# Kernel optimization log

Hardware: AMD Instinct MI355X
Metric: run time of the kernel (lower is better)

The kernel has to match this reference:

```python
"""Hybrid diffusion / flow-matching backbone: DEPTH layers of one trunk with two parallel head groups per layer.

Group A is a chunked spatial-gating token MLP (gMLP style); group B is a bidirectional chunked gated linear attention (GLA). Both read the same adaLN-modulated, RMS-normalised input, and their outputs are concatenated into one output projection. The channel mixer is a dense SwiGLU FFN. Sandwich RMSNorm (pre and post) surrounds every sub-layer, and an adaLN gate scales each residual update. Context tokens form an un-noised prefix that runs through the same weights, modulated by c_ctx.

Inputs:
  x      (BATCH, SEQ, D_MODEL)      latent tokens, raster order over a GRID_W-wide grid
  c      (BATCH, D_MODEL)           per-sample conditioning vector
  ctx    (BATCH, CTX_LEN, D_MODEL)  context token sequence
  c_ctx  (D_MODEL,)                 learned conditioning vector for context tokens
  per-layer weights stacked along a leading DEPTH axis
Output: (BATCH, SEQ, D_MODEL) latent stream.
"""
import jax, jax.numpy as jnp
from jax import lax

D_MODEL = 2048
BATCH = 4
SEQ = 4096
DEPTH = 4

GRID_W = 64
CTX_LEN = 256
CHUNK = 128
ROWS_PER_CHUNK = CHUNK // GRID_W
MIX_W = D_MODEL
A_WIDTH = MIX_W // 2
A_HEADS = 8
A_HEAD_DIM = A_WIDTH // A_HEADS
B_WIDTH = MIX_W - A_WIDTH
B_HEADS = 4
B_DV = B_WIDTH // B_HEADS
B_DK = B_DV // 2
B_KEY_W = B_HEADS * B_DK
GATE_RANK = 16
GATE_TAU = 16.0
FFN_HIDDEN = -(-8 * D_MODEL // (3 * 256)) * 256
P_IN = 2 * A_WIDTH + 2 * B_KEY_W + 2 * B_WIDTH + 2 * GATE_RANK
EPS = 1e-6


def rms_norm(x, g):
    xf = x.astype(jnp.float32)
    y = xf * lax.rsqrt(jnp.mean(xf * xf, axis=-1, keepdims=True) + EPS)
    return (y * g.astype(jnp.float32)).astype(x.dtype)


def layer_norm(x, g, b):
    xf = x.astype(jnp.float32)
    mu = jnp.mean(xf, axis=-1, keepdims=True)
    var = jnp.mean(jnp.square(xf - mu), axis=-1, keepdims=True)
    y = (xf - mu) * lax.rsqrt(var + EPS)
    return (y * g.astype(jnp.float32) + b.astype(jnp.float32)).astype(x.dtype)


def modulate(h, shift, scale):
    return h * (1 + scale) + shift


def split_proj(p):
    sizes = (A_WIDTH, A_WIDTH, B_KEY_W, B_KEY_W, B_WIDTH, B_WIDTH, GATE_RANK, GATE_RANK)
    out, start = [], 0
    for s in sizes:
        out.append(p[..., start:start + s])
        start += s
    return out


def spatial_gating(u, v, ln_g, ln_b, w_s, b_s, n_chunks):
    bsz, length, _ = u.shape
    u = jax.nn.gelu(u).reshape(bsz, n_chunks, CHUNK, A_HEADS, A_HEAD_DIM)
    v = jax.nn.gelu(v).reshape(bsz, length, A_HEADS, A_HEAD_DIM)
    v = layer_norm(v, ln_g.reshape(A_HEADS, A_HEAD_DIM), ln_b.reshape(A_HEADS, A_HEAD_DIM))
    v = v.reshape(bsz, n_chunks, CHUNK, A_HEADS, A_HEAD_DIM)
    mixed = jnp.einsum('hij,bnjhd->bnihd', w_s, v) + b_s.T[None, None, :, :, None]
    return (u * mixed).reshape(bsz, length, A_WIDTH)


def gla_prep(q, k, v, d_f, d_b, wd2_f, bd_f, wd2_b, bd_b):
    bsz, length, _ = q.shape
    def heads(t, d):
        return t.astype(jnp.float32).reshape(bsz, length, B_HEADS, d)
    q = heads(q, B_DK) * (B_DK ** -0.5)
    k = heads(k, B_DK)
    v = heads(v, B_DV)
    la_f = heads(jax.nn.log_sigmoid((d_f @ wd2_f + bd_f).astype(jnp.float32)) / GATE_TAU, B_DK)
    la_b = heads(jax.nn.log_sigmoid((d_b @ wd2_b + bd_b).astype(jnp.float32)) / GATE_TAU, B_DK)
    return q, k, v, la_f, la_b


def gla_scan(q, k, v, log_a, s0):
    bsz, length, nh, _ = q.shape
    n = length // CHUNK
    def to_chunks(t):
        return t.reshape(bsz, n, CHUNK, nh, t.shape[-1]).transpose(1, 0, 3, 2, 4)
    tri = jnp.tril(jnp.ones((CHUNK, CHUNK), dtype=bool))[None, None, :, :, None]
    def step(s, inp):
        qc, kc, vc, gc = inp
        b = jnp.cumsum(gc, axis=2)
        b_last = b[:, :, -1:, :]
        rel = jnp.where(tri, b[:, :, :, None, :] - b[:, :, None, :, :], -jnp.inf)
        scores = jnp.einsum('bhid,bhjd,bhijd->bhij', qc, kc, jnp.exp(rel))
        o = jnp.einsum('bhij,bhje->bhie', scores, vc) + jnp.einsum('bhid,bhde->bhie', qc * jnp.exp(b), s)
        s = jnp.exp(b_last[:, :, 0, :, None]) * s + jnp.einsum('bhjd,bhje->bhde', kc * jnp.exp(b_last - b), vc)
        return s, o
    s_fin, o = lax.scan(step, s0, (to_chunks(q), to_chunks(k), to_chunks(v), to_chunks(log_a)))
    o = o.transpose(1, 0, 3, 2, 4).reshape(bsz, length, nh, -1)
    return o, s_fin


def bidir_gla(px, pc):
    qx, kx, vx, fx, bx = px
    qc, kc, vc, fc, bc = pc
    s0 = jnp.zeros((qx.shape[0], B_HEADS, B_DK, B_DV), jnp.float32)
    flip = lambda t: jnp.flip(t, axis=1)
    oc_f, sc_f = gla_scan(qc, kc, vc, fc, s0)
    ox_f, _ = gla_scan(qx, kx, vx, fx, sc_f)
    oc_b, sc_b = gla_scan(flip(qc), flip(kc), flip(vc), flip(bc), s0)
    ox_b, _ = gla_scan(flip(qx), flip(kx), flip(vx), flip(bx), sc_b)
    return ox_f + flip(ox_b), oc_f + flip(oc_b)


def gla_out(o, g, out_g):
    bsz, length = o.shape[:2]
    y = o * lax.rsqrt(jnp.mean(o * o, axis=-1, keepdims=True) + EPS) * out_g.astype(jnp.float32).reshape(B_HEADS, B_DV)
    return y.reshape(bsz, length, B_WIDTH).astype(g.dtype) * jax.nn.silu(g)


def swiglu(h, w_in, w_out):
    a, b = jnp.split(h @ w_in, 2, axis=-1)
    return (jax.nn.silu(a) * b) @ w_out


def trunk_layer(x, xc, c_act, cc_act, w_mod, b_mod, g_pre_mix, g_post_mix, g_pre_ffn, g_post_ffn, w_in, ln_g, ln_b, w_s, b_s, wd2_f, bd_f, wd2_b, bd_b, out_g, w_out, w_ffn_in, w_ffn_out, rows, update_ctx):
    mod_x = jnp.split((c_act @ w_mod + b_mod)[:, None, :], 6, axis=-1)
    mod_c = jnp.split(cc_act @ w_mod + b_mod, 6, axis=-1)
    hx = modulate(rms_norm(x, g_pre_mix), mod_x[0], mod_x[1])
    hc = modulate(rms_norm(xc, g_pre_mix), mod_c[0], mod_c[1])
    ux, vx, qx, kx, vvx, gx, dfx, dbx = split_proj(hx @ w_in)
    uc, vc, qc, kc, vvc, gc, dfc, dbc = split_proj(hc @ w_in)
    gla_x, gla_c = bidir_gla(gla_prep(qx, kx, vvx, dfx, dbx, wd2_f, bd_f, wd2_b, bd_b),
                             gla_prep(qc, kc, vvc, dfc, dbc, wd2_f, bd_f, wd2_b, bd_b))
    a_x = spatial_gating(ux, vx, ln_g, ln_b, w_s, b_s, rows // ROWS_PER_CHUNK)
    y_x = jnp.concatenate([a_x, gla_out(gla_x, gx, out_g)], axis=-1) @ w_out
    x = x + mod_x[2] * rms_norm(y_x, g_post_mix)
    f_x = swiglu(modulate(rms_norm(x, g_pre_ffn), mod_x[3], mod_x[4]), w_ffn_in, w_ffn_out)
    x = x + mod_x[5] * rms_norm(f_x, g_post_ffn)
    if update_ctx:
        a_c = spatial_gating(uc, vc, ln_g, ln_b, w_s, b_s, xc.shape[1] // CHUNK)
        y_c = jnp.concatenate([a_c, gla_out(gla_c, gc, out_g)], axis=-1) @ w_out
        xc = xc + mod_c[2] * rms_norm(y_c, g_post_mix)
        f_c = swiglu(modulate(rms_norm(xc, g_pre_ffn), mod_c[3], mod_c[4]), w_ffn_in, w_ffn_out)
        xc = xc + mod_c[5] * rms_norm(f_c, g_post_ffn)
    return x, xc


def setup_inputs(seed: int = 0) -> dict:
    key = jax.random.key(seed)
    ks = iter(jax.random.split(key, 32))
    f32 = jnp.float32
    def nrm(shape, scale=1.0):
        return jax.random.normal(next(ks), shape, f32) * scale
    def gain(shape):
        return 1.0 + nrm(shape, 0.05)
    L = DEPTH
    return {
        'x': nrm((BATCH, SEQ, D_MODEL)),
        'c': nrm((BATCH, D_MODEL)),
        'ctx': nrm((BATCH, CTX_LEN, D_MODEL)),
        'c_ctx': nrm((D_MODEL,)),
        'w_mod': nrm((L, D_MODEL, 6 * D_MODEL), 0.5 * D_MODEL ** -0.5),
        'b_mod': nrm((L, 6 * D_MODEL), 0.01),
        'g_pre_mix': gain((L, D_MODEL)),
        'g_post_mix': gain((L, D_MODEL)),
        'g_pre_ffn': gain((L, D_MODEL)),
        'g_post_ffn': gain((L, D_MODEL)),
        'w_in': nrm((L, D_MODEL, P_IN), D_MODEL ** -0.5),
        'gmlp_ln_g': gain((L, A_WIDTH)),
        'gmlp_ln_b': nrm((L, A_WIDTH), 0.01),
        'gmlp_ws': nrm((L, A_HEADS, CHUNK, CHUNK), CHUNK ** -0.5),
        'gmlp_bs': gain((L, A_HEADS, CHUNK)),
        'gla_wd2_fwd': nrm((L, GATE_RANK, B_KEY_W), GATE_RANK ** -0.5),
        'gla_bd_fwd': nrm((L, B_KEY_W), 0.1),
        'gla_wd2_bwd': nrm((L, GATE_RANK, B_KEY_W), GATE_RANK ** -0.5),
        'gla_bd_bwd': nrm((L, B_KEY_W), 0.1),
        'gla_out_g': gain((L, B_WIDTH)),
        'w_out': nrm((L, MIX_W, D_MODEL), MIX_W ** -0.5),
        'w_ffn_in': nrm((L, D_MODEL, 2 * FFN_HIDDEN), D_MODEL ** -0.5),
        'w_ffn_out': nrm((L, FFN_HIDDEN, D_MODEL), FFN_HIDDEN ** -0.5),
    }


def reference(x, c, ctx, c_ctx, w_mod, b_mod, g_pre_mix, g_post_mix, g_pre_ffn, g_post_ffn, w_in, gmlp_ln_g, gmlp_ln_b, gmlp_ws, gmlp_bs, gla_wd2_fwd, gla_bd_fwd, gla_wd2_bwd, gla_bd_bwd, gla_out_g, w_out, w_ffn_in, w_ffn_out):
    rows = x.shape[1] // GRID_W
    c_act = jax.nn.silu(c)
    cc_act = jax.nn.silu(c_ctx)
    xc = ctx
    for i in range(DEPTH):
        x, xc = trunk_layer(x, xc, c_act, cc_act, w_mod[i], b_mod[i], g_pre_mix[i], g_post_mix[i], g_pre_ffn[i], g_post_ffn[i], w_in[i], gmlp_ln_g[i], gmlp_ln_b[i], gmlp_ws[i], gmlp_bs[i], gla_wd2_fwd[i], gla_bd_fwd[i], gla_wd2_bwd[i], gla_bd_bwd[i], gla_out_g[i], w_out[i], w_ffn_in[i], w_ffn_out[i], rows, i < DEPTH - 1)
    return x
```

## Files before the change

### kernel.hip

```cpp
#include <hip/hip_runtime.h>
#include <cstdio>
#include <cstdint>
namespace pg8 {
#define PG8_LAS __attribute__((address_space(3)))
typedef unsigned short bf16_t;
typedef short bf16x8 __attribute__((ext_vector_type(8)));
typedef float f32x4 __attribute__((ext_vector_type(4)));
typedef unsigned u32x4 __attribute__((ext_vector_type(4)));
constexpr int BM = 256, BK = 64, HALF = 128, HTB = HALF * BK * 2  , STAGE_BYTES = 8 * HTB, NXCD = 8, WGM = 8;

__host__ __device__ __forceinline__ int lds_byte(int r, int c) { const int st = (r >> 4) * 2 + (c >> 5), rr = r & 15, cc = c & 31, ob = rr * 64 + cc * 2; return st * 1024 + (ob ^ (((ob >> 9) & 1) << 5)); }
__host__ __device__ __forceinline__ void stage_rc(int b, int& R, int& C) { const int st = b / 1024, sb = b % 1024, swz = sb ^ (((sb >> 9) & 1) << 5); R = (st >> 1) * 16 + swz / 64; C = (st & 1) * 32 + (swz % 64) / 2; }
__host__ __device__ __forceinline__ int perm32(int rho) { const int n = rho >> 4, i = rho & 15; return 8 * (i >> 2) + 4 * n + (i & 3); }

struct Unit { int pm, pn; };
struct Gemm { const bf16_t* A; const bf16_t* Bt; int M, N, K, pad; };

struct StaticOrder {
    int nM, nN, nwg, G, c;
    __host__ __device__ void init(int M, int N, int G_, int c_) { nM = M / BM; nN = N / BM; nwg = nM * nN; G = G_; c = c_; }
    __host__ __device__ bool next(int i, Unit& u) const {
        const long L = (long)i * G + c; if (L >= nwg) return false;
        int wgid = (int)L; { const int q = nwg / NXCD, r = nwg % NXCD, xcd = wgid % NXCD, off = wgid / NXCD; wgid = (xcd < r ? xcd * (q + 1) : r * (q + 1) + (xcd - r) * q) + off; }
        const int nig = WGM * nN, gid = wgid / nig, fm = gid * WGM, gsz = (nM - fm) < WGM ? (nM - fm) : WGM;
        u.pm = fm + ((wgid % nig) % gsz); u.pn = (wgid % nig) / gsz; return true;
    }
    __device__ __forceinline__ void a_ready(const Unit&) const {}
    __device__ __forceinline__ void done(const Unit&) const {}
};


__device__ __forceinline__ unsigned cvt_pk_bf16(float lo, float hi) { unsigned r; asm volatile("v_cvt_pk_bf16_f32 %0, %1, %2" : "=v"(r) : "v"(lo), "v"(hi)); return r; }
__device__ __forceinline__ float fast_sigmoid(float x) { return __builtin_amdgcn_rcpf(1.0f + __builtin_amdgcn_exp2f(-1.4426950408889634f * x)); }
__device__ __forceinline__ float gelu_tanh(float x) { const float y = 1.5957691216057308f * (x + 0.044715f * x * x * x); return x * fast_sigmoid(y); }
__device__ __forceinline__ float silu_f(float x) { return x * fast_sigmoid(x); }

struct EpiF32 {
    static constexpr bool PERM = false, AFTER_DRAIN = false;
    float* C; int ldc; int pad;
    __device__ __forceinline__ void operator()(const f32x4 (&acc)[2][2][4][2], const Unit& u, int wr, int wc, int fr, int fq) const {
        const int row0 = u.pm * BM + wr * 64 + fr, col0 = u.pn * BM + wc * 32 + 4 * fq;
#pragma unroll
        for (int ai = 0; ai < 2; ++ai)
#pragma unroll
            for (int m = 0; m < 4; ++m) { float* rowp = C + (size_t)(row0 + ai * HALF + m * 16) * ldc + col0;
#pragma unroll
                for (int bj = 0; bj < 2; ++bj)
#pragma unroll
                    for (int n = 0; n < 2; ++n) *(f32x4*)(rowp + bj * HALF + n * 16) = acc[ai][bj][m][n]; }
    }
};
struct EpiProj {
    static constexpr bool PERM = true, AFTER_DRAIN = false;
    bf16_t* O; int ldc; int ngelu;
    __device__ __forceinline__ void operator()(const f32x4 (&acc)[2][2][4][2], const Unit& u, int wr, int wc, int fr, int fq) const {
        const int row0 = u.pm * BM + wr * 64 + fr, col0 = u.pn * BM + wc * 32 + 8 * fq;
        const bool act = u.pn < ngelu;
#pragma unroll
        for (int ai = 0; ai < 2; ++ai)
#pragma unroll
            for (int m = 0; m < 4; ++m) { bf16_t* rowp = O + (size_t)(row0 + ai * HALF + m * 16) * ldc + col0;
#pragma unroll
                for (int bj = 0; bj < 2; ++bj) { f32x4 v0 = acc[ai][bj][m][0], v1 = acc[ai][bj][m][1];
                    if (act) {
#pragma unroll
                        for (int j = 0; j < 4; ++j) { v0[j] = gelu_tanh(v0[j]); v1[j] = gelu_tanh(v1[j]); } }
                    u32x4 w; w.x = cvt_pk_bf16(v0[0], v0[1]); w.y = cvt_pk_bf16(v0[2], v0[3]); w.z = cvt_pk_bf16(v1[0], v1[1]); w.w = cvt_pk_bf16(v1[2], v1[3]);
                    *(u32x4*)(rowp + bj * HALF) = w; } }
    }
};
struct EpiSwiglu {
    static constexpr bool PERM = true, AFTER_DRAIN = false;
    bf16_t* O; int ldc; int pad;
    __device__ __forceinline__ void operator()(const f32x4 (&acc)[2][2][4][2], const Unit& u, int wr, int wc, int fr, int fq) const {
        const int row0 = u.pm * BM + wr * 64 + fr, col0 = u.pn * HALF + wc * 32 + 8 * fq;
#pragma unroll
        for (int ai = 0; ai < 2; ++ai)
#pragma unroll
            for (int m = 0; m < 4; ++m) { bf16_t* rowp = O + (size_t)(row0 + ai * HALF + m * 16) * ldc + col0;
                f32x4 h0, h1;
#pragma unroll
                for (int j = 0; j < 4; ++j) { h0[j] = silu_f(acc[ai][0][m][0][j]) * acc[ai][1][m][0][j]; h1[j] = silu_f(acc[ai][0][m][1][j]) * acc[ai][1][m][1][j]; }
                u32x4 w; w.x = cvt_pk_bf16(h0[0], h0[1]); w.y = cvt_pk_bf16(h0[2], h0[3]); w.z = cvt_pk_bf16(h1[0], h1[1]); w.w = cvt_pk_bf16(h1[2], h1[3]);
                *(u32x4*)rowp = w; }
    }
};

template <class Epi, class Sched, bool ALIGN_EPI = false, bool SP2 = false>
__device__ __forceinline__ void gemm_phase(PG8_LAS unsigned char* lds, const Gemm g, const Sched& S, const Epi& E) {
    int tid_o = threadIdx.x; asm volatile("" : "+v"(tid_o));
    const int tid = tid_o, wid = __builtin_amdgcn_readfirstlane(tid >> 6), lane = tid & 63, wr = wid >> 2, wc = wid & 3, fr = lane & 15, fq = lane >> 4;
    const int K = g.K, nt = K / BK;
    unsigned voffA[2], voffB[2];
#pragma unroll
    for (int i = 0; i < 2; ++i) { int R, C; stage_rc(tid * 16 + i * 8192, R, C); const int Rb = Epi::PERM ? ((R & ~31) + perm32(R & 31)) : R;
        voffA[i] = (unsigned)(R * K + C) * 2u; voffB[i] = (unsigned)(Rb * K + C) * 2u; }
    const size_t kstep = (size_t)(BK * 2);
    const size_t hstep = (size_t)HALF * K * 2;
    const size_t tstep = 2 * hstep;
    const unsigned ldsw = (unsigned)wid * 1024u;
    const int aoff = lds_byte(wr * 64 + fr, fq * 8), boff = lds_byte(wc * 32 + fr, fq * 8);
#define PG8_SA(b, h) (((b) * 2 + (h)) * HTB)
#define PG8_SB(b, h) ((4 + (b) * 2 + (h)) * HTB)
#define PG8_STAGE(bufoff, gbase, voff) do { _Pragma("unroll") for (int _i = 0; _i < 2; ++_i) \
        __builtin_amdgcn_global_load_lds((const unsigned*)((const char*)(gbase) + (voff)[_i]), (PG8_LAS unsigned*)(lds + (bufoff) + ldsw + _i * 8192), 16, 0, 0); } while (0)
#define PG8_LDA(dst, b, h) do { _Pragma("unroll") for (int m = 0; m < 4; ++m) _Pragma("unroll") for (int k = 0; k < 2; ++k) dst[m][k] = *(const PG8_LAS bf16x8*)(lds + PG8_SA(b, h) + aoff + m * 2048 + k * 1024); } while (0)
#define PG8_LDB(dst, b, h) do { _Pragma("unroll") for (int n = 0; n < 2; ++n) _Pragma("unroll") for (int k = 0; k < 2; ++k) dst[n][k] = *(const PG8_LAS bf16x8*)(lds + PG8_SB(b, h) + boff + n * 2048 + k * 1024); } while (0)
#define PG8_MMA(ai, bj, At, Bt) do { __builtin_amdgcn_s_setprio(1); _Pragma("unroll") for (int m = 0; m < 4; ++m) _Pragma("unroll") for (int n = 0; n < 2; ++n) _Pragma("unroll") for (int k = 0; k < 2; ++k) \
        acc[ai][bj][m][n] = __builtin_amdgcn_mfma_f32_16x16x32_bf16(Bt[n][k], At[m][k], acc[ai][bj][m][n], 0, 0, 0); __builtin_amdgcn_s_setprio(0); } while (0)
#define PG8_WAIT_V(n) asm volatile("s_waitcnt vmcnt(" #n ")" ::: "memory")
#define PG8_WAIT_L(n) asm volatile("s_waitcnt lgkmcnt(" #n ")" ::: "memory")
#define PG8_BAR __builtin_amdgcn_s_barrier()
#define PG8_SCHED __builtin_amdgcn_sched_barrier(0)
    Unit cur, nxt; int ui = 0;
    if (!S.next(0, cur)) return;
    f32x4 acc[2][2][4][2];
#pragma unroll
    for (int a = 0; a < 2; ++a)
#pragma unroll
        for (int b = 0; b < 2; ++b)
#pragma unroll
            for (int m = 0; m < 4; ++m)
#pragma unroll
                for (int n = 0; n < 2; ++n) acc[a][b][m][n] = (f32x4){0.f, 0.f, 0.f, 0.f};
    bf16x8 At[4][2], B0[2][2], B1[2][2];
    const char* cA = (const char*)g.A + (size_t)cur.pm * tstep; const char* cB = (const char*)g.Bt + (size_t)cur.pn * tstep;
    S.a_ready(cur);
    if constexpr (SP2) {
        PG8_STAGE(PG8_SB(0, 0), cB, voffB); PG8_STAGE(PG8_SB(0, 1), cB + hstep, voffB); PG8_STAGE(PG8_SA(0, 0), cA, voffA); PG8_STAGE(PG8_SA(0, 1), cA + hstep, voffA);
        if (wr == 1) PG8_BAR;
        PG8_WAIT_V(2); PG8_BAR;
        PG8_STAGE(PG8_SB(1, 0), cB + kstep, voffB); PG8_STAGE(PG8_SA(1, 0), cA + kstep, voffA); PG8_STAGE(PG8_SB(1, 1), cB + hstep + kstep, voffB);
        PG8_WAIT_V(6); PG8_BAR;
    } else {
        PG8_STAGE(PG8_SB(0, 0), cB, voffB); PG8_STAGE(PG8_SA(0, 0), cA, voffA); PG8_STAGE(PG8_SB(0, 1), cB + hstep, voffB); PG8_STAGE(PG8_SA(0, 1), cA + hstep, voffA);
        if (wr == 1) PG8_BAR;
        PG8_WAIT_V(4); PG8_BAR;
        PG8_STAGE(PG8_SB(1, 0), cB + kstep, voffB); PG8_STAGE(PG8_SA(1, 0), cA + kstep, voffA); PG8_STAGE(PG8_SB(1, 1), cB + hstep + kstep, voffB);
        PG8_WAIT_V(6); PG8_BAR;
    }
    for (;;) {
        const bool has_next = S.next(ui + 1, nxt);
        const char* nA = has_next ? (const char*)g.A + (size_t)nxt.pm * tstep : cA; const char* nB = has_next ? (const char*)g.Bt + (size_t)nxt.pn * tstep : cB;
        for (int t = 0; t < nt; t += 2) {
            const bool last = (t == nt - 2);
            const char* a1 = cA + (size_t)(t + 1) * kstep;
            const char* a2 = last ? nA : cA + (size_t)(t + 2) * kstep; const char* b2 = last ? nB : cB + (size_t)(t + 2) * kstep;
            const char* a3 = a2 + kstep; const char* b3 = b2 + kstep;
            if (last && has_next) S.a_ready(nxt);
            if constexpr (SP2) {
            PG8_LDB(B0, 0, 0); PG8_LDB(B1, 0, 1); PG8_SCHED; PG8_LDA(At, 0, 0); PG8_STAGE(PG8_SA(1, 1), a1 + hstep, voffA);
            PG8_WAIT_V(8); PG8_WAIT_L(0); PG8_BAR; PG8_MMA(0, 0, At, B0); PG8_MMA(0, 1, At, B1); PG8_BAR; PG8_SCHED;
            PG8_LDA(At, 0, 1); PG8_STAGE(PG8_SB(0, 0), b2, voffB); PG8_STAGE(PG8_SB(0, 1), b2 + hstep, voffB); PG8_STAGE(PG8_SA(0, 0), a2, voffA);
            PG8_WAIT_V(8); PG8_WAIT_L(0); PG8_BAR; PG8_MMA(1, 0, At, B0); PG8_MMA(1, 1, At, B1); PG8_BAR; PG8_SCHED;
            PG8_LDB(B0, 1, 0); PG8_LDB(B1, 1, 1); PG8_SCHED; PG8_LDA(At, 1, 0); PG8_STAGE(PG8_SA(0, 1), a2 + hstep, voffA);
            PG8_WAIT_V(8); PG8_WAIT_L(0); PG8_BAR; PG8_MMA(0, 0, At, B0); PG8_MMA(0, 1, At, B1); PG8_BAR; PG8_SCHED;
            PG8_LDA(At, 1, 1); PG8_STAGE(PG8_SB(1, 0), b3, voffB); PG8_STAGE(PG8_SB(1, 1), b3 + hstep, voffB); PG8_STAGE(PG8_SA(1, 0), a3, voffA);
            PG8_WAIT_V(8); PG8_WAIT_L(0); PG8_BAR; PG8_MMA(1, 0, At, B0); PG8_MMA(1, 1, At, B1); PG8_BAR; PG8_SCHED;
            } else {
            PG8_LDB(B0, 0, 0); PG8_SCHED; PG8_LDA(At, 0, 0); PG8_STAGE(PG8_SA(1, 1), a1 + hstep, voffA);
            PG8_WAIT_L(8); PG8_BAR; PG8_WAIT_L(0); PG8_MMA(0, 0, At, B0); PG8_BAR; PG8_SCHED;
            PG8_LDB(B1, 0, 1); PG8_STAGE(PG8_SB(0, 0), b2, voffB);
            PG8_BAR; PG8_WAIT_L(0); PG8_MMA(0, 1, At, B1); PG8_BAR;
            PG8_LDA(At, 0, 1); PG8_STAGE(PG8_SA(0, 0), a2, voffA);
            PG8_BAR; PG8_WAIT_L(0); PG8_MMA(1, 0, At, B0); PG8_BAR; PG8_SCHED;
            PG8_STAGE(PG8_SB(0, 1), b2 + hstep, voffB);
            PG8_WAIT_V(6); PG8_BAR; PG8_MMA(1, 1, At, B1); PG8_BAR;
            PG8_LDB(B0, 1, 0); PG8_SCHED; PG8_LDA(At, 1, 0); PG8_STAGE(PG8_SA(0, 1), a2 + hstep, voffA);
            PG8_WAIT_L(8); PG8_BAR; PG8_WAIT_L(0); PG8_MMA(0, 0, At, B0); PG8_BAR; PG8_SCHED;
            PG8_LDB(B1, 1, 1); PG8_STAGE(PG8_SB(1, 0), b3, voffB);
            PG8_BAR; PG8_WAIT_L(0); PG8_MMA(0, 1, At, B1); PG8_BAR;
            PG8_LDA(At, 1, 1); PG8_STAGE(PG8_SA(1, 0), a3, voffA);
            PG8_BAR; PG8_WAIT_L(0); PG8_MMA(1, 0, At, B0); PG8_BAR; PG8_SCHED;
            PG8_STAGE(PG8_SB(1, 1), b3 + hstep, voffB);
            PG8_WAIT_V(6); PG8_BAR; PG8_MMA(1, 1, At, B1); PG8_BAR;
            }
        }
        if constexpr (ALIGN_EPI) { if (wr == 0) PG8_BAR; }
        if constexpr (!Epi::AFTER_DRAIN) { E(acc, cur, wr, wc, fr, fq); S.done(cur); }
        if (!has_next) break;
#pragma unroll
        for (int a = 0; a < 2; ++a)
#pragma unroll
            for (int b = 0; b < 2; ++b)
#pragma unroll
                for (int m = 0; m < 4; ++m)
#pragma unroll
                    for (int n = 0; n < 2; ++n) acc[a][b][m][n] = (f32x4){0.f, 0.f, 0.f, 0.f};
        cur = nxt; cA = nA; cB = nB; ++ui;
        if constexpr (ALIGN_EPI) { if (wr == 1) PG8_BAR; }
    }
    PG8_WAIT_V(0);
    if constexpr (!ALIGN_EPI) { if (wr == 0) PG8_BAR; }
    PG8_BAR;
    if constexpr (Epi::AFTER_DRAIN) { E.fused(acc, cur, wr, wc, fr, fq, lds, wid, lane); S.done(cur); }
#undef PG8_SA
#undef PG8_SB
#undef PG8_STAGE
#undef PG8_LDA
#undef PG8_LDB
#undef PG8_MMA
#undef PG8_WAIT_V
#undef PG8_WAIT_L
#undef PG8_BAR
#undef PG8_SCHED
}
}
#define XB_TMO      128
#define XB_XCNT(j)  (256  + 64 * (j))
#define XB_XSUB(j)  (1280 + 64 * (j))
#define XB_XGEN(j)  (2304 + 64 * (j))
#define XB_TOP      3328
#define XB_TOPGEN   3392
#define XCD_BAR_WORDS 3456
#define XB_SPIN_CAP (1u << 18)
#define LAS __attribute__((address_space(3)))

__device__ __forceinline__ unsigned xb_ld(unsigned* p)              { return __hip_atomic_load(p, __ATOMIC_RELAXED, __HIP_MEMORY_SCOPE_AGENT); }
__device__ __forceinline__ unsigned xb_add(unsigned* p, unsigned v) { return __hip_atomic_fetch_add(p, v, __ATOMIC_RELAXED, __HIP_MEMORY_SCOPE_AGENT); }
__device__ __forceinline__ unsigned xb_xcc_id() { return (unsigned)__builtin_amdgcn_s_getreg((3 << 11) | 20) & 0xFu; }
#define XB_SPIN(cond, bar) do { unsigned _sp = 0; while (cond) { __builtin_amdgcn_s_sleep(1); \
    if ((++_sp & 255u) == 0u) { if (xb_ld(&(bar)[XB_TMO])) break; if (_sp > XB_SPIN_CAP) { atomicAdd(&(bar)[XB_TMO], 1u); break; } } } } while (0)

struct XcdBarrier {
    unsigned* bar; unsigned x;
    volatile LAS unsigned* st;
};

__device__ __forceinline__ XcdBarrier xcd_barrier_post(unsigned* bar, volatile LAS unsigned* st) {
    XcdBarrier b; b.bar = bar; b.x = xb_xcc_id(); b.st = st;
    if (threadIdx.x == 0) (void)xb_add(&bar[XB_XCNT(b.x)], 1u);
    return b;
}
__device__ __forceinline__ void xcd_barrier_complete(unsigned* bar, unsigned x, unsigned& nloc, unsigned& nx) {
    const unsigned G = gridDim.x * gridDim.y * gridDim.z;
    unsigned sum, cnt, mine, sp = 0u;
    for (;;) {
        sum = 0u; cnt = 0u; mine = 0u;
#pragma unroll
        for (unsigned j = 0; j < 16; ++j) { const unsigned c = xb_ld(&bar[XB_XCNT(j)]); sum += c; cnt += (c > 0u) ? 1u : 0u; mine = (j == x) ? c : mine; }
        if (sum == G) break;
        __builtin_amdgcn_s_sleep(1);
        if ((++sp & 255u) == 0u) { if (xb_ld(&bar[XB_TMO])) break; if (sp > XB_SPIN_CAP) { atomicAdd(&bar[XB_TMO], 1u); break; } }
    }
    nloc = mine > 0u ? mine : 1u; nx = cnt > 0u ? cnt : 1u;
}

__device__ __forceinline__ void xcd_barrier(const XcdBarrier& b) {
    asm volatile("s_waitcnt vmcnt(0)" ::: "memory");
    __syncthreads();
    if (threadIdx.x == 0) {
        unsigned* bar = b.bar;
        __builtin_amdgcn_s_waitcnt(0);
        unsigned nloc = b.st[0], nx = b.st[1];
        if (nloc == 0u) { xcd_barrier_complete(bar, b.x, nloc, nx); b.st[0] = nloc; b.st[1] = nx; }
        const unsigned old = xb_add(&bar[XB_XSUB(b.x)], 1u);
        const unsigned gen = old / nloc;
        if (old + 1u == (gen + 1u) * nloc) {
            __builtin_amdgcn_fence(__ATOMIC_RELEASE, "agent");
            asm volatile("s_waitcnt vmcnt(0)" ::: "memory");
            const unsigned og = xb_add(&bar[XB_TOP], 1u);
            const unsigned tg = og / nx;
            if (og + 1u == (tg + 1u) * nx) xb_add(&bar[XB_TOPGEN], 1u);
            else XB_SPIN(xb_ld(&bar[XB_TOPGEN]) == tg, bar);
            __builtin_amdgcn_fence(__ATOMIC_ACQUIRE, "agent");
            xb_add(&bar[XB_XGEN(b.x)], 1u);
            asm volatile("s_waitcnt vmcnt(0)" ::: "memory");
        } else {
            XB_SPIN(xb_ld(&bar[XB_XGEN(b.x)]) == gen, bar);
            __builtin_amdgcn_fence(__ATOMIC_ACQUIRE, "agent");
            asm volatile("s_waitcnt vmcnt(0)" ::: "memory");
        }
    }
    __syncthreads();
}

typedef unsigned short bf16;
typedef float f32x4 __attribute__((ext_vector_type(4)));
typedef unsigned u32x4 __attribute__((ext_vector_type(4)));
typedef unsigned u32x2 __attribute__((ext_vector_type(2)));
constexpr int D = 2048, NB = 4, SEQ = 4096, NL = 4, CTX = 256, CH = 128;
constexpr int MX = NB * SEQ, MC = NB * CTX, M = MX + MC;
constexpr int PIN = 5152, NP = 5376, FF = 5632, NMOD = 6 * D;
constexpr int C_U = 0, C_V = 1024, C_Q = 2048, C_K = 2560, C_VV = 3072, C_G = 4096, C_DF = 5120, C_DB = 5136;
constexpr int NCHUNK = M / CH;
constexpr float EPS = 1e-6f;
constexpr size_t MiB = 1u << 20;
constexpr size_t WS_CTL = 0, WS_MOD = 1 * MiB, ZERO_BYTES = 2 * MiB, WS_WIN = 2 * MiB, WS_WOUT = WS_WIN + 84 * MiB, WS_WFI = WS_WOUT + 32 * MiB, WS_WFO = WS_WFI + 176 * MiB,
                 WS_X = WS_WFO + 88 * MiB, WS_H = WS_X + 136 * MiB, WS_P = WS_H + 68 * MiB, WS_CAT = WS_P + 179 * MiB, WS_Y = WS_CAT + 68 * MiB, WS_HID = WS_Y + 136 * MiB,
                 WS_DS = WS_HID + 187 * MiB, WS_SP = WS_DS + 136 * MiB, WS_DEC = WS_SP + 68 * MiB, WS_WSB = WS_DEC + 1 * MiB, WS_END = WS_WSB + 1 * MiB;
static_assert((size_t)NL * NP * D * 2 <= 84 * MiB && (size_t)NL * 2 * FF * D * 2 <= 176 * MiB && (size_t)NL * D * FF * 2 <= 88 * MiB && (size_t)M * NP * 2 <= 179 * MiB && (size_t)M * FF * 2 <= 187 * MiB, "ws map");
constexpr int CW_BAR = 4096;
constexpr int LDS_BYTES = 163840, MISC_OFF = LDS_BYTES - 256;

__device__ __forceinline__ float bf2f(bf16 b) { return __uint_as_float(((unsigned)b) << 16); }
__device__ __forceinline__ unsigned f2bf(float f) { unsigned u = __float_as_uint(f); return (u + 0x7fffu + ((u >> 16) & 1u)) >> 16; }
__device__ __forceinline__ unsigned pk2(float lo, float hi) { return f2bf(lo) | (f2bf(hi) << 16); }
__device__ __forceinline__ float wave_sum(float v) {
#pragma unroll
    for (int o = 1; o < 64; o <<= 1) v += __shfl_xor(v, o);
    return v;
}
__device__ __forceinline__ float sigmoid_acc(float x) { return 1.0f / (1.0f + __expf(-x)); }
__device__ __forceinline__ float silu_acc(float x) { return x * sigmoid_acc(x); }
__device__ __forceinline__ float log_sigmoid(float z) { return fminf(z, 0.f) - log1pf(__expf(-fabsf(z))); }
__device__ __forceinline__ int mod_row(int row) { return row < MX ? row / SEQ : NB; }
#define LDS_WAIT() asm volatile("s_waitcnt lgkmcnt(0)" ::: "memory")


__device__ __forceinline__ int map_col(int mode, int r) {
    if (mode == 0) return r;
    if (mode == 1) return r < PIN ? r : -1;
    const int pn = r >> 8, rr = r & 255; return rr < 128 ? pn * 128 + rr : FF + pn * 128 + (rr - 128);
}
__device__ __forceinline__ void transpose_item(const float* W, int K, int Nsrc, bf16* T, int n0, int c0, int k0, LAS float* scr, int lane) {
    if (c0 >= 0) {
#pragma unroll 8
        for (int i = 0; i < 32; ++i) { const int kk = 2 * i + (lane >> 5); scr[kk * 33 + (lane & 31)] = W[(size_t)(k0 + kk) * Nsrc + c0 + (lane & 31)]; }
    } else {
#pragma unroll 8
        for (int i = 0; i < 32; ++i) { const int kk = 2 * i + (lane >> 5); scr[kk * 33 + (lane & 31)] = 0.f; }
    }
    LDS_WAIT(); asm volatile("" ::: "memory");
    const int c = lane & 7;
#pragma unroll
    for (int j = 0; j < 4; ++j) { const int n = (lane >> 3) + 8 * j; const LAS float* s = scr + (8 * c) * 33 + n;
        u32x4 o; o.x = pk2(s[0 * 33], s[1 * 33]); o.y = pk2(s[2 * 33], s[3 * 33]); o.z = pk2(s[4 * 33], s[5 * 33]); o.w = pk2(s[6 * 33], s[7 * 33]);
        *(u32x4*)(T + (size_t)(n0 + n) * K + k0 + 8 * c) = o; }
    LDS_WAIT(); asm volatile("" ::: "memory");
}
__device__ __forceinline__ void conv_matrix(const float* W, bf16* T, int K, int Nsrc, int Ndst, int mode, int& it0, int gw, int ngw, LAS float* scr, int lane) {
    const int nblk = Ndst / 32, per_layer = (K / 64) * nblk, total = NL * per_layer;
    int first = ((gw - it0) % ngw + ngw) % ngw;
    for (int it = first; it < total; it += ngw) {
        const int l = it / per_layer, r = it % per_layer, kb = r / nblk, nb = r % nblk;
        transpose_item(W + (size_t)l * K * Nsrc, K, Nsrc, T + (size_t)l * Ndst * K, 32 * nb, map_col(mode, 32 * nb), 64 * kb, scr, lane);
    }
    it0 += total;
}
struct RowArgs { const float* xin_x; const float* xin_c; const float* Y; float* X; float* out; bf16* H; const float* modA; const float* modB; const float* gA; const float* gB; int mode; int write_h; int to_out; int pad; };
__device__ __forceinline__ void row_pass(const RowArgs& a, int row, int lane) {
    const int mr = mod_row(row);
    const float* xsrc = (a.mode == 2 || a.xin_x == nullptr) ? a.X + (size_t)row * D : (row < MX ? a.xin_x + (size_t)row * D : a.xin_c + (size_t)(row - MX) * D);
    f32x4 x[8];
#pragma unroll
    for (int j = 0; j < 8; ++j) x[j] = *(const f32x4*)(xsrc + 4 * lane + 256 * j);
    if (a.mode != 0) {
        const float* yr = a.Y + (size_t)row * D; const float* mg = a.modA + (size_t)mr * NMOD + (a.mode == 1 ? 2 : 5) * D;
        f32x4 y[8]; float ss = 0.f;
#pragma unroll
        for (int j = 0; j < 8; ++j) { y[j] = *(const f32x4*)(yr + 4 * lane + 256 * j); ss += (y[j][0] * y[j][0] + y[j][1] * y[j][1]) + (y[j][2] * y[j][2] + y[j][3] * y[j][3]); }
        const float rstd = rsqrtf(wave_sum(ss) * (1.f / D) + EPS);
#pragma unroll
        for (int j = 0; j < 8; ++j) { const f32x4 g = *(const f32x4*)(a.gA + 4 * lane + 256 * j), mm = *(const f32x4*)(mg + 4 * lane + 256 * j); x[j] = x[j] + mm * (y[j] * rstd * g); }
        float* dst = (a.to_out && row < MX) ? a.out + (size_t)row * D : a.X + (size_t)row * D;
        if (!(a.to_out && row >= MX)) {
#pragma unroll
            for (int j = 0; j < 8; ++j) *(f32x4*)(dst + 4 * lane + 256 * j) = x[j]; }
    }
    if (a.write_h) {
        float ss = 0.f;
#pragma unroll
        for (int j = 0; j < 8; ++j) ss += (x[j][0] * x[j][0] + x[j][1] * x[j][1]) + (x[j][2] * x[j][2] + x[j][3] * x[j][3]);
        const float rstd = rsqrtf(wave_sum(ss) * (1.f / D) + EPS);
        const float* msh = (a.mode == 1 ? a.modA + (size_t)mr * NMOD + 3 * D : a.modB + (size_t)mr * NMOD);
        const float* msc = msh + D;
        bf16* hr = a.H + (size_t)row * D;
#pragma unroll
        for (int j = 0; j < 8; ++j) { const f32x4 g = *(const f32x4*)(a.gB + 4 * lane + 256 * j), sh = *(const f32x4*)(msh + 4 * lane + 256 * j), sc = *(const f32x4*)(msc + 4 * lane + 256 * j);
            const f32x4 h = (x[j] * rstd * g) * (sc + 1.0f) + sh; u32x2 w; w.x = pk2(h[0], h[1]); w.y = pk2(h[2], h[3]); *(u32x2*)(hr + 4 * lane + 256 * j) = w; }
    }
}

__device__ __forceinline__ void gmlp_unit_simple(const bf16* P, bf16* CAT, const float* ln_g, const float* ln_b, const float* ws, const float* bs, int cid, int h, LAS float* vln, int tid) {
    { const int j = tid >> 2, qd = tid & 3; const bf16* vp = P + (size_t)(cid * CH + j) * NP + C_V + h * 128 + qd * 32;
      float v[32]; float s = 0.f;
#pragma unroll
      for (int i = 0; i < 4; ++i) { const u32x4 w = *(const u32x4*)(vp + 8 * i);
#pragma unroll
          for (int e = 0; e < 4; ++e) { v[8 * i + 2 * e] = __uint_as_float(w[e] << 16); v[8 * i + 2 * e + 1] = __uint_as_float(w[e] & 0xffff0000u); } }
#pragma unroll
      for (int i = 0; i < 32; ++i) s += v[i];
      s += __shfl_xor(s, 1); s += __shfl_xor(s, 2); const float mu = s * (1.f / 128.f); float q = 0.f;
#pragma unroll
      for (int i = 0; i < 32; ++i) { v[i] -= mu; q += v[i] * v[i]; }
      q += __shfl_xor(q, 1); q += __shfl_xor(q, 2); const float rstd = rsqrtf(q * (1.f / 128.f) + EPS);
#pragma unroll
      for (int i = 0; i < 32; ++i) { const int d = qd * 32 + i; vln[j * CH + d] = v[i] * rstd * ln_g[h * 128 + d] + ln_b[h * 128 + d]; } }
    __syncthreads();
    const int d = tid & 127, ig = __builtin_amdgcn_readfirstlane(tid >> 7);
    for (int ii = 0; ii < 32; ++ii) { const int i = ig * 32 + ii; const float* wr = ws + ((size_t)h * CH + i) * CH; float acc = 0.f;
#pragma unroll 16
        for (int j = 0; j < CH; ++j) acc += wr[j] * vln[j * CH + d];
        const size_t row = (size_t)cid * CH + i; const float u = bf2f(P[row * NP + C_U + h * 128 + d]);
        CAT[row * D + h * 128 + d] = (bf16)f2bf(u * (acc + bs[h * CH + i])); }
    __syncthreads();
}


typedef short bf16x8 __attribute__((ext_vector_type(8)));
typedef short s16x4 __attribute__((ext_vector_type(4)));
typedef short v4i16_t __attribute__((ext_vector_type(4)));
constexpr int PQ = 288, PV = 544;
constexpr int L_QT = 0, L_KT = 36864, L_ST = 0, L_V = 73728, L_DF = 143360, L_TOT = 151552;
__device__ __forceinline__ s16x4 tr_read(const LAS unsigned char* p) { return __builtin_bit_cast(s16x4, __builtin_amdgcn_ds_read_tr16_b64_v4i16((LAS v4i16_t*)p)); }
__device__ __forceinline__ bf16x8 cat8(s16x4 lo, s16x4 hi) { return (bf16x8){lo[0], lo[1], lo[2], lo[3], hi[0], hi[1], hi[2], hi[3]}; }
__device__ __forceinline__ float logsig_fast(float z) { return fminf(z, 0.f) - __logf(1.0f + __expf(-fabsf(z))); }
__device__ __forceinline__ f32x4 mfma16(bf16x8 a, bf16x8 b, f32x4 c) { return __builtin_amdgcn_mfma_f32_16x16x32_bf16(a, b, c, 0, 0, 0); }

__device__ __forceinline__ void load_v_tile(const bf16* P, int cid, int h, LAS unsigned char* V, int tid) {
#pragma unroll
    for (int i = 0; i < 8; ++i) { const int idx = tid + 512 * i, row = idx >> 5, ch = idx & 31;
        const u32x4 w = *(const u32x4*)(P + (size_t)(cid * CH + row) * NP + C_VV + h * 256 + ch * 8); *(LAS u32x4*)(V + row * PV + ch * 16) = w; }
}
template <int MODE> __device__ __forceinline__ void gla_prep(const bf16* P, const float* wd2, const float* bd, float* dec_out, int cid, int h, int dir, LAS unsigned char* lds, int tid) {
    LAS float* DF = (LAS float*)(lds + L_DF); LAS float* TOT = (LAS float*)(lds + L_TOT);
    LAS bf16* QT = (LAS bf16*)(lds + L_QT); LAS bf16* KT = (LAS bf16*)(lds + L_KT);
    asm volatile("" : "+v"(tid));
    const int d = tid & 127, seg = tid >> 7;
    { const int j = tid >> 2, r0 = (tid & 3) * 4; const u32x2 w = *(const u32x2*)(P + (size_t)(cid * CH + j) * NP + (dir ? C_DB : C_DF) + r0);
      const f32x4 f = {__uint_as_float(w.x << 16), __uint_as_float(w.x & 0xffff0000u), __uint_as_float(w.y << 16), __uint_as_float(w.y & 0xffff0000u)}; *(LAS f32x4*)(DF + j * 16 + r0) = f; }
    float wd[16];
#pragma unroll
    for (int r = 0; r < 16; ++r) wd[r] = wd2[r * 512 + h * 128 + d];
    const float bdv = bd[h * 128 + d];
    __syncthreads();
    float bl[32]; float run = 0.f;
#pragma unroll
    for (int jj = 0; jj < 32; ++jj) { const int pos = 32 * seg + jj, j = dir ? 127 - pos : pos; const LAS f32x4* dfp = (const LAS f32x4*)(DF + j * 16);
        const f32x4 a = dfp[0], b = dfp[1], c = dfp[2], e = dfp[3];
        float z = bdv;
        z += a[0] * wd[0]; z += a[1] * wd[1]; z += a[2] * wd[2]; z += a[3] * wd[3]; z += b[0] * wd[4]; z += b[1] * wd[5]; z += b[2] * wd[6]; z += b[3] * wd[7];
        z += c[0] * wd[8]; z += c[1] * wd[9]; z += c[2] * wd[10]; z += c[3] * wd[11]; z += e[0] * wd[12]; z += e[1] * wd[13]; z += e[2] * wd[14]; z += e[3] * wd[15];
        run += logsig_fast(z) * (1.f / 16.f); bl[jj] = run; }
    TOT[seg * 128 + d] = run;
    __syncthreads();
    float off = 0.f, tot = 0.f;
#pragma unroll
    for (int s = 0; s < 4; ++s) { const float t = TOT[s * 128 + d]; tot += t; off += (s < seg) ? t : 0.f; }
    if (MODE == 0) { if (seg == 0) dec_out[d] = __expf(tot); }
#pragma unroll
    for (int j8 = 0; j8 < 4; ++j8) {
        float kv[8], qv[8];
#pragma unroll
        for (int t = 0; t < 8; ++t) { const int pos = 32 * seg + 8 * j8 + t, j = dir ? 127 - pos : pos; const bf16* pr = P + (size_t)(cid * CH + j) * NP + h * 128 + d;
            kv[t] = bf2f(pr[C_K]); qv[t] = (MODE == 1) ? bf2f(pr[C_Q]) : 0.f; }
#pragma unroll
        for (int t = 0; t < 8; ++t) { const int jj = 8 * j8 + t, pos = 32 * seg + jj, j = dir ? 127 - pos : pos; const float b = bl[jj] + off;
            if (MODE == 0) { KT[j * (PQ / 2) + d] = (bf16)f2bf(kv[t] * __expf(tot - b)); }
            else { QT[j * (PQ / 2) + d] = (bf16)f2bf(qv[t] * 0.08838834764831845f * __expf(b)); KT[j * (PQ / 2) + d] = (bf16)f2bf(kv[t] * __expf(-b)); } }
        asm volatile("" ::: "memory");
    }
}
__device__ __forceinline__ void gla_g1_unit(const bf16* P, const float* wd2, const float* bd, float* DS, float* DEC, int cid, int h, int dir, LAS unsigned char* lds, int tid, int lane, int wave) {
    const int unit = (cid * 4 + h) * 2 + dir;
    asm volatile("" : "+v"(tid));
    load_v_tile(P, cid, h, lds + L_V, tid);
    gla_prep<0>(P, wd2, bd, DEC + (size_t)unit * 128, cid, h, dir, lds, tid);
    __syncthreads();
    int t2 = tid; asm volatile("" : "+v"(t2)); (void)lane;
    const int wdb = wave >> 1, we = wave & 1, g = (t2 >> 4) & 3, li = t2 & 15, q = li >> 2, p = li & 3;
    f32x4 acc[2][8];
#pragma unroll
    for (int dt = 0; dt < 2; ++dt)
#pragma unroll
        for (int et = 0; et < 8; ++et) acc[dt][et] = (f32x4){0.f, 0.f, 0.f, 0.f};
    const LAS unsigned char* KT = lds + L_KT; const LAS unsigned char* V = lds + L_V;
#pragma unroll
    for (int ks = 0; ks < 4; ++ks) { const int row = 32 * ks + 8 * g + q;
        bf16x8 X[2];
#pragma unroll
        for (int dt = 0; dt < 2; ++dt) X[dt] = cat8(tr_read(KT + row * PQ + (32 * wdb + 16 * dt + 4 * p) * 2), tr_read(KT + (row + 4) * PQ + (32 * wdb + 16 * dt + 4 * p) * 2));
#pragma unroll
        for (int et = 0; et < 8; ++et) { const bf16x8 Y = cat8(tr_read(V + row * PV + (128 * we + 16 * et + 4 * p) * 2), tr_read(V + (row + 4) * PV + (128 * we + 16 * et + 4 * p) * 2));
            acc[0][et] = mfma16(X[0], Y, acc[0][et]); acc[1][et] = mfma16(X[1], Y, acc[1][et]); } }
#pragma unroll
    for (int dt = 0; dt < 2; ++dt)
#pragma unroll
        for (int et = 0; et < 8; ++et) { const int e = 128 * we + 16 * et + li, d0 = 32 * wdb + 16 * dt + 4 * g; *(f32x4*)(DS + ((size_t)unit * 256 + e) * 128 + d0) = acc[dt][et]; }
    __syncthreads();
}
__device__ __forceinline__ int gla_chain_cid(int s, int b, int dir) { return dir ? (s < 2 ? 128 + 2 * b + (1 - s) : 32 * b + 31 - (s - 2)) : (s < 2 ? 128 + 2 * b + s : 32 * b + (s - 2)); }
__device__ __forceinline__ void gla_g2_item(const float* DS, const float* DEC, bf16* SP, int item) {
    const int chain = item >> 13, ed = item & 8191, b = chain >> 3, h = (chain >> 1) & 3, dir = chain & 1, e = ed >> 5, d0 = (ed & 31) * 4;
    f32x4 S = {0.f, 0.f, 0.f, 0.f};
#pragma unroll 2
    for (int s = 0; s < 34; ++s) { const int cid = gla_chain_cid(s, b, dir), unit = (cid * 4 + h) * 2 + dir; const size_t off = ((size_t)unit * 256 + e) * 128 + d0;
        const f32x4 dec = *(const f32x4*)(DEC + (size_t)unit * 128 + d0), ds = *(const f32x4*)(DS + off);
        u32x2 w; w.x = pk2(S[0], S[1]); w.y = pk2(S[2], S[3]); *(u32x2*)(SP + off) = w;
        S = dec * S + ds; }
}
__device__ __forceinline__ void gla_g3_unit(const bf16* P, const float* wd2f, const float* bdf, const float* wd2b, const float* bdb, const bf16* SP, const float* out_g, bf16* CAT,
                                            int cid, int h, LAS unsigned char* lds, int tid, int lane, int wave) {
    asm volatile("" : "+v"(tid));
    load_v_tile(P, cid, h, lds + L_V, tid);
    const int w = wave; (void)lane;
    const LAS unsigned char* QT = lds + L_QT; const LAS unsigned char* KT = lds + L_KT; LAS unsigned char* ST = lds + L_ST; const LAS unsigned char* V = lds + L_V;
    f32x4 o[16];
#pragma unroll
    for (int et = 0; et < 16; ++et) o[et] = (f32x4){0.f, 0.f, 0.f, 0.f};
#pragma unroll
    for (int dir = 0; dir < 2; ++dir) {
        const int unit = (cid * 4 + h) * 2 + dir;
        gla_prep<1>(P, dir ? wd2b : wd2f, dir ? bdb : bdf, nullptr, cid, h, dir, lds, tid);
        __syncthreads();
        int t2 = tid; asm volatile("" : "+v"(t2));
        const int g = (t2 >> 4) & 3, li = t2 & 15, q = li >> 2, p = li & 3;
        u32x4 sp[8];
#pragma unroll
        for (int i = 0; i < 8; ++i) sp[i] = *(const u32x4*)(SP + (size_t)unit * 32768 + (size_t)(tid + 512 * i) * 8);
        bf16x8 Yq[4];
#pragma unroll
        for (int ks = 0; ks < 4; ++ks) Yq[ks] = *(const LAS bf16x8*)(QT + (16 * w + li) * PQ + (32 * ks + 8 * g) * 2);
        bf16x8 Pf[4];
#pragma unroll
        for (int kp = 0; kp < 4; ++kp) {
            f32x4 s0 = {0.f, 0.f, 0.f, 0.f}, s1 = {0.f, 0.f, 0.f, 0.f};
            const int t0 = 2 * kp, t1 = 2 * kp + 1;
            const bool a0 = dir ? (t0 >= w) : (t0 <= w), a1 = dir ? (t1 >= w) : (t1 <= w);
            if (a0) {
#pragma unroll
                for (int ks = 0; ks < 4; ++ks) s0 = mfma16(*(const LAS bf16x8*)(KT + (16 * t0 + li) * PQ + (32 * ks + 8 * g) * 2), Yq[ks], s0); }
            if (a1) {
#pragma unroll
                for (int ks = 0; ks < 4; ++ks) s1 = mfma16(*(const LAS bf16x8*)(KT + (16 * t1 + li) * PQ + (32 * ks + 8 * g) * 2), Yq[ks], s1); }
            if (t0 == w) {
#pragma unroll
                for (int r = 0; r < 4; ++r) { const bool keep = dir ? (4 * g + r >= li) : (4 * g + r <= li); s0[r] = keep ? s0[r] : 0.f; } }
            if (t1 == w) {
#pragma unroll
                for (int r = 0; r < 4; ++r) { const bool keep = dir ? (4 * g + r >= li) : (4 * g + r <= li); s1[r] = keep ? s1[r] : 0.f; } }
            u32x4 pw; pw.x = pg8::cvt_pk_bf16(s0[0], s0[1]); pw.y = pg8::cvt_pk_bf16(s0[2], s0[3]); pw.z = pg8::cvt_pk_bf16(s1[0], s1[1]); pw.w = pg8::cvt_pk_bf16(s1[2], s1[3]);
            Pf[kp] = __builtin_bit_cast(bf16x8, pw);
        }
#pragma unroll
        for (int kp = 0; kp < 4; ++kp) {
            const bool act = dir ? (2 * kp + 1 >= w) : (2 * kp <= w);
            if (act) {
#pragma unroll
                for (int et = 0; et < 16; ++et) { const bf16x8 Xv = cat8(tr_read(V + (32 * kp + 4 * g + q) * PV + (16 * et + 4 * p) * 2), tr_read(V + (32 * kp + 16 + 4 * g + q) * PV + (16 * et + 4 * p) * 2));
                    o[et] = mfma16(Xv, Pf[kp], o[et]); } }
        }
        __syncthreads();
#pragma unroll
        for (int i = 0; i < 8; ++i) { const int idx = tid + 512 * i; *(LAS u32x4*)(ST + (idx >> 4) * PQ + (idx & 15) * 16) = sp[i]; }
        __syncthreads();
#pragma unroll
        for (int et = 0; et < 16; ++et)
#pragma unroll
            for (int ks = 0; ks < 4; ++ks) o[et] = mfma16(*(const LAS bf16x8*)(ST + (16 * et + li) * PQ + (32 * ks + 8 * g) * 2), Yq[ks], o[et]);
        __syncthreads();
    }
    int t3 = tid; asm volatile("" : "+v"(t3));
    const int g = (t3 >> 4) & 3, li = t3 & 15;
    float ss = 0.f;
#pragma unroll
    for (int et = 0; et < 16; ++et) ss += (o[et][0] * o[et][0] + o[et][1] * o[et][1]) + (o[et][2] * o[et][2] + o[et][3] * o[et][3]);
    ss += __shfl_xor(ss, 16); ss += __shfl_xor(ss, 32);
    const float rstd = rsqrtf(ss * (1.f / 256.f) + EPS);
    const size_t row = (size_t)cid * CH + 16 * w + li;
#pragma unroll
    for (int et = 0; et < 16; ++et) { const int e0 = h * 256 + 16 * et + 4 * g; const f32x4 gg = *(const f32x4*)(out_g + e0); const u32x2 gw = *(const u32x2*)(P + row * NP + C_G + e0);
        const float g0 = __uint_as_float(gw.x << 16), g1 = __uint_as_float(gw.x & 0xffff0000u), g2 = __uint_as_float(gw.y << 16), g3 = __uint_as_float(gw.y & 0xffff0000u);
        u32x2 ow; ow.x = pk2(o[et][0] * rstd * gg[0] * silu_acc(g0), o[et][1] * rstd * gg[1] * silu_acc(g1)); ow.y = pk2(o[et][2] * rstd * gg[2] * silu_acc(g2), o[et][3] * rstd * gg[3] * silu_acc(g3));
        *(u32x2*)(CAT + row * D + 1024 + e0) = ow; }
}

__device__ __forceinline__ void gmlp_unit_fast(const bf16* P, bf16* CAT, const float* ln_g, const float* ln_b, const bf16* WSB, const float* bs, int cid, int h, LAS unsigned char* lds, int tid, int wave) {
    asm volatile("" : "+v"(tid));
    LAS unsigned char* VL = lds;
    { const int j = tid >> 2, qd = tid & 3; const bf16* vp = P + (size_t)(cid * CH + j) * NP + C_V + h * 128 + qd * 32;
      float v[32]; float s = 0.f;
#pragma unroll
      for (int i = 0; i < 4; ++i) { const u32x4 w = *(const u32x4*)(vp + 8 * i);
#pragma unroll
          for (int e = 0; e < 4; ++e) { v[8 * i + 2 * e] = __uint_as_float(w[e] << 16); v[8 * i + 2 * e + 1] = __uint_as_float(w[e] & 0xffff0000u); } }
#pragma unroll
      for (int i = 0; i < 32; ++i) s += v[i];
      s += __shfl_xor(s, 1); s += __shfl_xor(s, 2); const float mu = s * (1.f / 128.f); float q = 0.f;
#pragma unroll
      for (int i = 0; i < 32; ++i) { v[i] -= mu; q += v[i] * v[i]; }
      q += __shfl_xor(q, 1); q += __shfl_xor(q, 2); const float rstd = rsqrtf(q * (1.f / 128.f) + EPS);
      const float* gp = ln_g + h * 128 + qd * 32; const float* bp = ln_b + h * 128 + qd * 32;
#pragma unroll
      for (int i = 0; i < 4; ++i) { const f32x4 g0 = *(const f32x4*)(gp + 8 * i), g1 = *(const f32x4*)(gp + 8 * i + 4), b0 = *(const f32x4*)(bp + 8 * i), b1 = *(const f32x4*)(bp + 8 * i + 4);
          u32x4 o; o.x = pk2(v[8 * i + 0] * rstd * g0[0] + b0[0], v[8 * i + 1] * rstd * g0[1] + b0[1]); o.y = pk2(v[8 * i + 2] * rstd * g0[2] + b0[2], v[8 * i + 3] * rstd * g0[3] + b0[3]);
          o.z = pk2(v[8 * i + 4] * rstd * g1[0] + b1[0], v[8 * i + 5] * rstd * g1[1] + b1[1]); o.w = pk2(v[8 * i + 6] * rstd * g1[2] + b1[2], v[8 * i + 7] * rstd * g1[3] + b1[3]);
          *(LAS u32x4*)(VL + j * PQ + (qd * 32 + 8 * i) * 2) = o; } }
    __syncthreads();
    int t2 = tid; asm volatile("" : "+v"(t2));
    const int g = (t2 >> 4) & 3, li = t2 & 15, q = li >> 2, p = li & 3, w = wave;
    bf16x8 Yw[4];
#pragma unroll
    for (int ks = 0; ks < 4; ++ks) Yw[ks] = *(const bf16x8*)(WSB + ((size_t)(h * CH + 16 * w + li)) * CH + 32 * ks + 8 * g);
    f32x4 acc[8];
#pragma unroll
    for (int dt = 0; dt < 8; ++dt) acc[dt] = (f32x4){0.f, 0.f, 0.f, 0.f};
#pragma unroll
    for (int ks = 0; ks < 4; ++ks)
#pragma unroll
        for (int dt = 0; dt < 8; ++dt) { const bf16x8 X = cat8(tr_read(VL + (32 * ks + 8 * g + q) * PQ + (16 * dt + 4 * p) * 2), tr_read(VL + (32 * ks + 8 * g + q + 4) * PQ + (16 * dt + 4 * p) * 2));
            acc[dt] = mfma16(X, Yw[ks], acc[dt]); }
    const size_t row = (size_t)cid * CH + 16 * w + li; const float bsv = bs[h * CH + 16 * w + li];
#pragma unroll
    for (int dt = 0; dt < 8; ++dt) { const int c0 = h * 128 + 16 * dt + 4 * g; const u32x2 uw = *(const u32x2*)(P + row * NP + C_U + c0);
        const float u0 = __uint_as_float(uw.x << 16), u1 = __uint_as_float(uw.x & 0xffff0000u), u2 = __uint_as_float(uw.y << 16), u3 = __uint_as_float(uw.y & 0xffff0000u);
        u32x2 ow; ow.x = pk2(u0 * (acc[dt][0] + bsv), u1 * (acc[dt][1] + bsv)); ow.y = pk2(u2 * (acc[dt][2] + bsv), u3 * (acc[dt][3] + bsv));
        *(u32x2*)(CAT + row * D + c0) = ow; }
    __syncthreads();
}

constexpr int NPH = 2 + 9 * NL;
struct Args { const float* in[23]; float* out; unsigned char* ws; int ph_lo, ph_hi, li, pad; };

#define IN(k) (lo <= (k) && (k) < hi)
#define PHASE_IDS() int tid = tid0; asm volatile("" : "+v"(tid)); const int lane = tid & 63, wave = __builtin_amdgcn_readfirstlane(tid >> 6), gw = bid * 8 + wave, ngw = G * 8; (void)lane; (void)gw; (void)ngw
#define SEAM(k) do { if (IN(k) && IN((k) + 1)) xcd_barrier(bar); } while (0)
template <int l> __device__ __forceinline__ void run_layer(const Args& a, LAS unsigned char* lds, const XcdBarrier& bar, int tid0, int G, int bid, int lo, int hi) {
    unsigned char* ws = a.ws;
    const float* x = a.in[0]; const float* ctx = a.in[2];
    const float* g_pre_mix = a.in[6]; const float* g_post_mix = a.in[7]; const float* g_pre_ffn = a.in[8]; const float* g_post_ffn = a.in[9];
    const float* ln_g = a.in[11]; const float* ln_b = a.in[12]; const float* gws = a.in[13]; const float* gbs = a.in[14];
    const float* wd2f = a.in[15]; const float* bdf = a.in[16]; const float* wd2b = a.in[17]; const float* bdb = a.in[18];
    const float* out_g = a.in[19];
    float* MOD = (float*)(ws + WS_MOD); bf16* WIN = (bf16*)(ws + WS_WIN); bf16* WOUT = (bf16*)(ws + WS_WOUT); bf16* WFI = (bf16*)(ws + WS_WFI); bf16* WFO = (bf16*)(ws + WS_WFO);
    float* X = (float*)(ws + WS_X); bf16* H = (bf16*)(ws + WS_H); bf16* P = (bf16*)(ws + WS_P); bf16* CAT = (bf16*)(ws + WS_CAT); float* Y = (float*)(ws + WS_Y); bf16* HID = (bf16*)(ws + WS_HID);
    float* DS = (float*)(ws + WS_DS); bf16* SP = (bf16*)(ws + WS_SP); float* DEC = (float*)(ws + WS_DEC); bf16* WSB = (bf16*)(ws + WS_WSB);
        const int pb = 2 + 9 * l;
        const float* modl = MOD + (size_t)l * 5 * NMOD;
        if (IN(pb + 0)) { pg8::Gemm g{H, WIN + (size_t)l * NP * D, M, NP, D}; pg8::StaticOrder S; S.init(M, NP, G, bid); pg8::EpiProj E{P, NP, 8};
            pg8::gemm_phase<pg8::EpiProj, pg8::StaticOrder, true, true>(lds, g, S, E); }
        SEAM(pb + 0);
        if (IN(pb + 1)) { PHASE_IDS();
            for (int u = bid; u < NCHUNK * 8; u += G)
                gmlp_unit_fast(P, CAT, ln_g + l * 1024, ln_b + l * 1024, WSB + (size_t)l * 8 * CH * CH, gbs + l * 8 * CH, u >> 3, u & 7, lds, tid, wave);
            for (int u = bid; u < NCHUNK * 8; u += G) { const int dir = u & 1, h = (u >> 1) & 3, cid = u >> 3;
                gla_g1_unit(P, (dir ? wd2b : wd2f) + l * 16 * 512, (dir ? bdb : bdf) + l * 512, DS, DEC, cid, h, dir, lds, tid, lane, wave); }
        }
        SEAM(pb + 1);
        if (IN(pb + 2)) { PHASE_IDS();
            for (int it = bid * 512 + tid; it < 32 * 8192; it += G * 512) gla_g2_item(DS, DEC, SP, it);
        }
        SEAM(pb + 2);
        if (IN(pb + 3)) { PHASE_IDS();
            for (int u = bid; u < NCHUNK * 4; u += G)
                gla_g3_unit(P, wd2f + l * 16 * 512, bdf + l * 512, wd2b + l * 16 * 512, bdb + l * 512, SP, out_g + l * 1024, CAT, u >> 2, u & 3, lds, tid, lane, wave);
        }
        SEAM(pb + 3);
        if (IN(pb + 4)) { pg8::Gemm g{CAT, WOUT + (size_t)l * D * D, M, D, D}; pg8::StaticOrder S; S.init(M, D, G, bid); pg8::EpiF32 E{Y, D};
            pg8::gemm_phase<pg8::EpiF32, pg8::StaticOrder, true, true>(lds, g, S, E); }
        SEAM(pb + 4);
        if (IN(pb + 5)) { PHASE_IDS();
            RowArgs r{}; r.xin_x = l == 0 ? x : nullptr; r.xin_c = l == 0 ? ctx : nullptr; r.Y = Y; r.X = X; r.H = H; r.modA = modl; r.gA = g_post_mix + l * D; r.gB = g_pre_ffn + l * D; r.mode = 1; r.write_h = 1;
            for (int row = gw; row < M; row += ngw) row_pass(r, row, lane);
        }
        SEAM(pb + 5);
        if (IN(pb + 6)) { pg8::Gemm g{H, WFI + (size_t)l * 2 * FF * D, M, 2 * FF, D}; pg8::StaticOrder S; S.init(M, 2 * FF, G, bid); pg8::EpiSwiglu E{HID, FF};
            pg8::gemm_phase<pg8::EpiSwiglu, pg8::StaticOrder, true, true>(lds, g, S, E); }
        SEAM(pb + 6);
        if (IN(pb + 7)) { pg8::Gemm g{HID, WFO + (size_t)l * D * FF, M, D, FF}; pg8::StaticOrder S; S.init(M, D, G, bid); pg8::EpiF32 E{Y, D};
            pg8::gemm_phase<pg8::EpiF32, pg8::StaticOrder, true, true>(lds, g, S, E); }
        SEAM(pb + 7);
        if (IN(pb + 8)) { PHASE_IDS();
            RowArgs r{}; r.Y = Y; r.X = X; r.out = a.out; r.H = H; r.modA = modl; r.modB = modl + 5 * NMOD; r.gA = g_post_ffn + l * D; r.gB = g_pre_mix + (l + 1 < NL ? l + 1 : l) * D; r.mode = 2; r.write_h = (l + 1 < NL); r.to_out = (l + 1 == NL);
            for (int row = gw; row < M; row += ngw) row_pass(r, row, lane);
        }
        SEAM(pb + 8);
}
__global__ void __launch_bounds__(512, 2) mega(Args a) {
    extern __shared__ __attribute__((aligned(16))) unsigned char lds_raw[];
    LAS unsigned char* lds = (LAS unsigned char*)lds_raw;
    const int tid0 = threadIdx.x;
    const int G = gridDim.x, bid = blockIdx.x;
    volatile LAS unsigned* MISC = (volatile LAS unsigned*)(lds + MISC_OFF);
    if (tid0 < 32) MISC[tid0] = 0u;
    __syncthreads();
    unsigned char* ws = a.ws;
    const int lo = a.ph_lo, hi = a.ph_hi;
    XcdBarrier bar; bar.bar = (unsigned*)(ws + WS_CTL) + CW_BAR + a.li * XCD_BAR_WORDS; bar.x = 0; bar.st = nullptr;
    if (hi - lo > 1) bar = xcd_barrier_post((unsigned*)(ws + WS_CTL) + CW_BAR + a.li * XCD_BAR_WORDS, MISC + 8);
    const float* x = a.in[0]; const float* c = a.in[1]; const float* ctx = a.in[2]; const float* cctx = a.in[3];
    const float* w_mod = a.in[4]; const float* b_mod = a.in[5];
    const float* g_pre_mix = a.in[6]; const float* g_post_mix = a.in[7]; const float* g_pre_ffn = a.in[8]; const float* g_post_ffn = a.in[9];
    const float* w_in = a.in[10]; const float* ln_g = a.in[11]; const float* ln_b = a.in[12]; const float* gws = a.in[13]; const float* gbs = a.in[14];
    const float* wd2f = a.in[15]; const float* bdf = a.in[16]; const float* wd2b = a.in[17]; const float* bdb = a.in[18];
    const float* out_g = a.in[19]; const float* w_out = a.in[20]; const float* w_fi = a.in[21]; const float* w_fo = a.in[22];
    float* MOD = (float*)(ws + WS_MOD); bf16* WIN = (bf16*)(ws + WS_WIN); bf16* WOUT = (bf16*)(ws + WS_WOUT); bf16* WFI = (bf16*)(ws + WS_WFI); bf16* WFO = (bf16*)(ws + WS_WFO);
    float* X = (float*)(ws + WS_X); bf16* H = (bf16*)(ws + WS_H); bf16* P = (bf16*)(ws + WS_P); bf16* CAT = (bf16*)(ws + WS_CAT); float* Y = (float*)(ws + WS_Y); bf16* HID = (bf16*)(ws + WS_HID);
    float* DS = (float*)(ws + WS_DS); bf16* SP = (bf16*)(ws + WS_SP); float* DEC = (float*)(ws + WS_DEC); bf16* WSB = (bf16*)(ws + WS_WSB);

    if (IN(0)) { PHASE_IDS();
        LAS float* act = (LAS float*)(lds + 8 * 8448);
        for (int i = tid; i < 5 * D; i += 512) { const int r = i / D, k = i % D; const float v = r < NB ? c[r * D + k] : cctx[k]; act[i] = silu_acc(v); }
        __syncthreads();
        for (int item = wave * G + bid; item < NL * (NMOD / 32); item += ngw) {
            const int cg = item % (NMOD / 32), l = item / (NMOD / 32), kq = lane >> 3;
            const int j = cg * 32 + 4 * (lane & 7);
            const float* w = w_mod + ((size_t)l * D + kq) * NMOD + j;
            f32x4 a0 = {0.f, 0.f, 0.f, 0.f}, a1 = a0, a2 = a0, a3 = a0, a4 = a0;
#pragma unroll 8
            for (int i = 0; i < D / 8; ++i) { const f32x4 xv = *(const f32x4*)(w + (size_t)(8 * i) * NMOD); const int k = 8 * i + kq;
                a0 += xv * act[0 * D + k]; a1 += xv * act[1 * D + k]; a2 += xv * act[2 * D + k]; a3 += xv * act[3 * D + k]; a4 += xv * act[4 * D + k]; }
#pragma unroll
            for (int t = 0; t < 4; ++t) {
#pragma unroll
                for (int o = 8; o < 64; o <<= 1) { a0[t] += __shfl_xor(a0[t], o); a1[t] += __shfl_xor(a1[t], o); a2[t] += __shfl_xor(a2[t], o); a3[t] += __shfl_xor(a3[t], o); a4[t] += __shfl_xor(a4[t], o); } }
            if (kq == 0) { const f32x4 bb = *(const f32x4*)(b_mod + (size_t)l * NMOD + j); float* o = MOD + (size_t)l * 5 * NMOD + j;
                *(f32x4*)(o) = a0 + bb; *(f32x4*)(o + NMOD) = a1 + bb; *(f32x4*)(o + 2 * NMOD) = a2 + bb; *(f32x4*)(o + 3 * NMOD) = a3 + bb; *(f32x4*)(o + 4 * NMOD) = a4 + bb; }
        }
        for (int it = bid * 512 + tid; it < NL * 8 * CH * CH / 8; it += G * 512) { const f32x4 a0 = *(const f32x4*)(gws + (size_t)it * 8), a1 = *(const f32x4*)(gws + (size_t)it * 8 + 4);
            u32x4 o; o.x = pk2(a0[0], a0[1]); o.y = pk2(a0[2], a0[3]); o.z = pk2(a1[0], a1[1]); o.w = pk2(a1[2], a1[3]); *(u32x4*)(WSB + (size_t)it * 8) = o; }
        LAS float* scr = (LAS float*)(lds + wave * 8448);
        int it0 = 0;
        conv_matrix(w_in, WIN, D, PIN, NP, 1, it0, gw, ngw, scr, lane);
        conv_matrix(w_out, WOUT, D, D, D, 0, it0, gw, ngw, scr, lane);
        conv_matrix(w_fi, WFI, D, 2 * FF, 2 * FF, 2, it0, gw, ngw, scr, lane);
        conv_matrix(w_fo, WFO, FF, D, D, 0, it0, gw, ngw, scr, lane);
    }
    SEAM(0);
    if (IN(1)) { PHASE_IDS();
        RowArgs r{}; r.xin_x = x; r.xin_c = ctx; r.X = X; r.H = H; r.modB = MOD; r.gB = g_pre_mix; r.mode = 0; r.write_h = 1;
        for (int row = gw; row < M; row += ngw) row_pass(r, row, lane);
    }
    SEAM(1);
    run_layer<0>(a, lds, bar, tid0, G, bid, lo, hi);
    run_layer<1>(a, lds, bar, tid0, G, bid, lo, hi);
    run_layer<2>(a, lds, bar, tid0, G, bid, lo, hi);
    run_layer<3>(a, lds, bar, tid0, G, bid, lo, hi);
#undef IN
#undef SEAM
}

#ifndef MK_SPLIT
#define MK_SPLIT 0
#endif
extern "C" void kernel_launch(void* const* d_in, const int* in_sizes, int n_in, void* d_out, int out_size, void* d_ws, size_t ws_size, hipStream_t stream) {
    static int grid = 0;
    if (grid == 0) {
        if (n_in != 23 || ws_size < WS_END || out_size != MX * D) { fprintf(stderr, "kernel_launch: unexpected shapes (n_in %d, ws %zu, out %d)\n", n_in, ws_size, out_size); grid = -1; return; }
        int dev = 0, cus = 0, per_cu = 0;
        if (hipGetDevice(&dev) != hipSuccess || hipDeviceGetAttribute(&cus, hipDeviceAttributeMultiprocessorCount, dev) != hipSuccess) { grid = -1; return; }
        if (hipFuncSetAttribute((const void*)mega, hipFuncAttributeMaxDynamicSharedMemorySize, LDS_BYTES) != hipSuccess) { fprintf(stderr, "kernel_launch: hipFuncSetAttribute failed\n"); grid = -1; return; }
        if (hipOccupancyMaxActiveBlocksPerMultiprocessor(&per_cu, (const void*)mega, 512, LDS_BYTES) != hipSuccess || per_cu < 1) { fprintf(stderr, "kernel_launch: occupancy query says %d\n", per_cu); }
        (void)hipGetLastError();
        grid = cus;
    }
    if (grid < 0) return;
    (void)hipMemsetAsync((char*)d_ws + WS_CTL, 0, ZERO_BYTES, stream);
    Args a{};
    for (int i = 0; i < 23; ++i) a.in[i] = (const float*)d_in[i];
    a.out = (float*)d_out; a.ws = (unsigned char*)d_ws;
#if MK_SPLIT
    for (int p = 0; p < NPH; ++p) { a.ph_lo = p; a.ph_hi = p + 1; a.li = 0; hipLaunchKernelGGL(mega, dim3(grid), dim3(512), LDS_BYTES, stream, a); }
#else
    a.ph_lo = 0; a.ph_hi = NPH; a.li = 0;
    hipLaunchKernelGGL(mega, dim3(grid), dim3(512), LDS_BYTES, stream, a);
#endif
}
```

Measured before the change: 8.795 ms.

## Store GLA intermediates and projections in bf16, reuse gated Q/K across stages

The out-projection and FFN-out GEMMs now write bf16 instead of fp32, and the GLA chunk-state buffer DS is stored in bf16 with the decay factor folded in. Gated Q/K tiles computed in the first GLA stage are saved to a new workspace buffer, so the third stage loads them directly instead of recomputing the decay prep for each direction. The change also software-pipelines global loads into registers before LDS stores, batches LDS reads ahead of MFMA chains, and adds a DUP_MASK repeat macro for per-phase timing experiments. Halving these buffers cuts memory traffic, at the cost of extra rounding error on residual updates and chunk states.

```diff
diff --git a/kernel.hip b/kernel.hip
--- a/kernel.hip
+++ b/kernel.hip
@@ -288,7 +288,7 @@
 constexpr size_t MiB = 1u << 20;
 constexpr size_t WS_CTL = 0, WS_MOD = 1 * MiB, ZERO_BYTES = 2 * MiB, WS_WIN = 2 * MiB, WS_WOUT = WS_WIN + 84 * MiB, WS_WFI = WS_WOUT + 32 * MiB, WS_WFO = WS_WFI + 176 * MiB,
                  WS_X = WS_WFO + 88 * MiB, WS_H = WS_X + 136 * MiB, WS_P = WS_H + 68 * MiB, WS_CAT = WS_P + 179 * MiB, WS_Y = WS_CAT + 68 * MiB, WS_HID = WS_Y + 136 * MiB,
-                 WS_DS = WS_HID + 187 * MiB, WS_SP = WS_DS + 136 * MiB, WS_DEC = WS_SP + 68 * MiB, WS_WSB = WS_DEC + 1 * MiB, WS_END = WS_WSB + 1 * MiB;
+                 WS_DS = WS_HID + 187 * MiB, WS_SP = WS_DS + 136 * MiB, WS_DEC = WS_SP + 68 * MiB, WS_WSB = WS_DEC + 1 * MiB, WS_QK = WS_WSB + 1 * MiB, WS_END = WS_QK + 68 * MiB;
 static_assert((size_t)NL * NP * D * 2 <= 84 * MiB && (size_t)NL * 2 * FF * D * 2 <= 176 * MiB && (size_t)NL * D * FF * 2 <= 88 * MiB && (size_t)M * NP * 2 <= 179 * MiB && (size_t)M * FF * 2 <= 187 * MiB, "ws map");
 constexpr int CW_BAR = 4096;
 constexpr int LDS_BYTES = 163840, MISC_OFF = LDS_BYTES - 256;
@@ -338,7 +338,7 @@
     }
     it0 += total;
 }
-struct RowArgs { const float* xin_x; const float* xin_c; const float* Y; float* X; float* out; bf16* H; const float* modA; const float* modB; const float* gA; const float* gB; int mode; int write_h; int to_out; int pad; };
+struct RowArgs { const float* xin_x; const float* xin_c; const bf16* Y; float* X; float* out; bf16* H; const float* modA; const float* modB; const float* gA; const float* gB; int mode; int write_h; int to_out; int pad; };
 __device__ __forceinline__ void row_pass(const RowArgs& a, int row, int lane) {
     const int mr = mod_row(row);
     const float* xsrc = (a.mode == 2 || a.xin_x == nullptr) ? a.X + (size_t)row * D : (row < MX ? a.xin_x + (size_t)row * D : a.xin_c + (size_t)(row - MX) * D);
@@ -346,10 +346,10 @@
 #pragma unroll
     for (int j = 0; j < 8; ++j) x[j] = *(const f32x4*)(xsrc + 4 * lane + 256 * j);
     if (a.mode != 0) {
-        const float* yr = a.Y + (size_t)row * D; const float* mg = a.modA + (size_t)mr * NMOD + (a.mode == 1 ? 2 : 5) * D;
+        const bf16* yr = a.Y + (size_t)row * D; const float* mg = a.modA + (size_t)mr * NMOD + (a.mode == 1 ? 2 : 5) * D;
         f32x4 y[8]; float ss = 0.f;
 #pragma unroll
-        for (int j = 0; j < 8; ++j) { y[j] = *(const f32x4*)(yr + 4 * lane + 256 * j); ss += (y[j][0] * y[j][0] + y[j][1] * y[j][1]) + (y[j][2] * y[j][2] + y[j][3] * y[j][3]); }
+        for (int j = 0; j < 8; ++j) { const u32x2 yw = *(const u32x2*)(yr + 4 * lane + 256 * j); y[j] = (f32x4){__uint_as_float(yw.x << 16), __uint_as_float(yw.x & 0xffff0000u), __uint_as_float(yw.y << 16), __uint_as_float(yw.y & 0xffff0000u)}; ss += (y[j][0] * y[j][0] + y[j][1] * y[j][1]) + (y[j][2] * y[j][2] + y[j][3] * y[j][3]); }
         const float rstd = rsqrtf(wave_sum(ss) * (1.f / D) + EPS);
 #pragma unroll
         for (int j = 0; j < 8; ++j) { const f32x4 g = *(const f32x4*)(a.gA + 4 * lane + 256 * j), mm = *(const f32x4*)(mg + 4 * lane + 256 * j); x[j] = x[j] + mm * (y[j] * rstd * g); }
@@ -408,16 +408,23 @@
 __device__ __forceinline__ float logsig_fast(float z) { return fminf(z, 0.f) - __logf(1.0f + __expf(-fabsf(z))); }
 __device__ __forceinline__ f32x4 mfma16(bf16x8 a, bf16x8 b, f32x4 c) { return __builtin_amdgcn_mfma_f32_16x16x32_bf16(a, b, c, 0, 0, 0); }
 
-__device__ __forceinline__ void load_v_tile(const bf16* P, int cid, int h, LAS unsigned char* V, int tid) {
-#pragma unroll
-    for (int i = 0; i < 8; ++i) { const int idx = tid + 512 * i, row = idx >> 5, ch = idx & 31;
-        const u32x4 w = *(const u32x4*)(P + (size_t)(cid * CH + row) * NP + C_VV + h * 256 + ch * 8); *(LAS u32x4*)(V + row * PV + ch * 16) = w; }
-}
-template <int MODE> __device__ __forceinline__ void gla_prep(const bf16* P, const float* wd2, const float* bd, float* dec_out, int cid, int h, int dir, LAS unsigned char* lds, int tid) {
+__device__ __forceinline__ void v_tile_issue(const bf16* P, int cid, int h, u32x4 (&vr)[8], int tid) {
+#pragma unroll
+    for (int i = 0; i < 8; ++i) { const int idx = tid + 512 * i, row = idx >> 5, ch = idx & 31; vr[i] = *(const u32x4*)(P + (size_t)(cid * CH + row) * NP + C_VV + h * 256 + ch * 8); }
+}
+__device__ __forceinline__ void v_tile_park(const u32x4 (&vr)[8], LAS unsigned char* V, int tid) {
+#pragma unroll
+    for (int i = 0; i < 8; ++i) { const int idx = tid + 512 * i, row = idx >> 5, ch = idx & 31; *(LAS u32x4*)(V + row * PV + ch * 16) = vr[i]; }
+}
+__device__ __forceinline__ void gla_prep(const bf16* P, const float* wd2, const float* bd, float* dec_out, int cid, int h, int dir, LAS unsigned char* lds, int tid) {
     LAS float* DF = (LAS float*)(lds + L_DF); LAS float* TOT = (LAS float*)(lds + L_TOT);
     LAS bf16* QT = (LAS bf16*)(lds + L_QT); LAS bf16* KT = (LAS bf16*)(lds + L_KT);
     asm volatile("" : "+v"(tid));
     const int d = tid & 127, seg = tid >> 7;
+    u32x4 rk[4], rq[4];
+#pragma unroll
+    for (int i = 0; i < 4; ++i) { const int idx = tid + 512 * i, row = idx >> 4, ch = idx & 15; const bf16* pr = P + (size_t)(cid * CH + row) * NP + h * 128 + ch * 8;
+        rk[i] = *(const u32x4*)(pr + C_K); rq[i] = *(const u32x4*)(pr + C_Q); }
     { const int j = tid >> 2, r0 = (tid & 3) * 4; const u32x2 w = *(const u32x2*)(P + (size_t)(cid * CH + j) * NP + (dir ? C_DB : C_DF) + r0);
       const f32x4 f = {__uint_as_float(w.x << 16), __uint_as_float(w.x & 0xffff0000u), __uint_as_float(w.y << 16), __uint_as_float(w.y & 0xffff0000u)}; *(LAS f32x4*)(DF + j * 16 + r0) = f; }
     float wd[16];
@@ -434,76 +441,87 @@
         z += c[0] * wd[8]; z += c[1] * wd[9]; z += c[2] * wd[10]; z += c[3] * wd[11]; z += e[0] * wd[12]; z += e[1] * wd[13]; z += e[2] * wd[14]; z += e[3] * wd[15];
         run += logsig_fast(z) * (1.f / 16.f); bl[jj] = run; }
     TOT[seg * 128 + d] = run;
+#pragma unroll
+    for (int i = 0; i < 4; ++i) { const int idx = tid + 512 * i, row = idx >> 4, ch = idx & 15;
+        *(LAS u32x4*)((LAS unsigned char*)KT + row * PQ + ch * 16) = rk[i]; *(LAS u32x4*)((LAS unsigned char*)QT + row * PQ + ch * 16) = rq[i]; }
     __syncthreads();
     float off = 0.f, tot = 0.f;
 #pragma unroll
     for (int s = 0; s < 4; ++s) { const float t = TOT[s * 128 + d]; tot += t; off += (s < seg) ? t : 0.f; }
-    if (MODE == 0) { if (seg == 0) dec_out[d] = __expf(tot); }
-#pragma unroll
-    for (int j8 = 0; j8 < 4; ++j8) {
-        float kv[8], qv[8];
-#pragma unroll
-        for (int t = 0; t < 8; ++t) { const int pos = 32 * seg + 8 * j8 + t, j = dir ? 127 - pos : pos; const bf16* pr = P + (size_t)(cid * CH + j) * NP + h * 128 + d;
-            kv[t] = bf2f(pr[C_K]); qv[t] = (MODE == 1) ? bf2f(pr[C_Q]) : 0.f; }
-#pragma unroll
-        for (int t = 0; t < 8; ++t) { const int jj = 8 * j8 + t, pos = 32 * seg + jj, j = dir ? 127 - pos : pos; const float b = bl[jj] + off;
-            if (MODE == 0) { KT[j * (PQ / 2) + d] = (bf16)f2bf(kv[t] * __expf(tot - b)); }
-            else { QT[j * (PQ / 2) + d] = (bf16)f2bf(qv[t] * 0.08838834764831845f * __expf(b)); KT[j * (PQ / 2) + d] = (bf16)f2bf(kv[t] * __expf(-b)); } }
-        asm volatile("" ::: "memory");
-    }
-}
-__device__ __forceinline__ void gla_g1_unit(const bf16* P, const float* wd2, const float* bd, float* DS, float* DEC, int cid, int h, int dir, LAS unsigned char* lds, int tid, int lane, int wave) {
+    if (seg == 0) { const float dc = __expf(tot); dec_out[d] = dc; DF[d] = dc; }
+#pragma unroll
+    for (int jj = 0; jj < 32; ++jj) { const int pos = 32 * seg + jj, j = dir ? 127 - pos : pos; const float b = bl[jj] + off;
+        const float k = bf2f(KT[j * (PQ / 2) + d]), q = bf2f(QT[j * (PQ / 2) + d]), eb = __expf(b);
+        QT[j * (PQ / 2) + d] = (bf16)f2bf(q * 0.08838834764831845f * eb); KT[j * (PQ / 2) + d] = (bf16)f2bf(k * __builtin_amdgcn_rcpf(eb)); }
+}
+__device__ __forceinline__ void gla_g1_unit(const bf16* P, const float* wd2, const float* bd, bf16* DS, float* DEC, bf16* QKG, int cid, int h, int dir, LAS unsigned char* lds, int tid, int lane, int wave) {
     const int unit = (cid * 4 + h) * 2 + dir;
     asm volatile("" : "+v"(tid));
-    load_v_tile(P, cid, h, lds + L_V, tid);
-    gla_prep<0>(P, wd2, bd, DEC + (size_t)unit * 128, cid, h, dir, lds, tid);
+    u32x4 vr[8]; v_tile_issue(P, cid, h, vr, tid);
+    gla_prep(P, wd2, bd, DEC + (size_t)unit * 128, cid, h, dir, lds, tid);
+    v_tile_park(vr, lds + L_V, tid);
     __syncthreads();
     int t2 = tid; asm volatile("" : "+v"(t2)); (void)lane;
     const int wdb = wave >> 1, we = wave & 1, g = (t2 >> 4) & 3, li = t2 & 15, q = li >> 2, p = li & 3;
+    const LAS unsigned char* QT = lds + L_QT; const LAS unsigned char* KT = lds + L_KT; const LAS unsigned char* V = lds + L_V;
+    { bf16* dst = QKG + (size_t)unit * 32768;
+#pragma unroll
+      for (int i = 0; i < 4; ++i) { const int idx = t2 + 512 * i, row = idx >> 4, ch = idx & 15;
+          *(u32x4*)(dst + row * 128 + ch * 8) = *(const LAS u32x4*)(QT + row * PQ + ch * 16); *(u32x4*)(dst + 16384 + row * 128 + ch * 8) = *(const LAS u32x4*)(KT + row * PQ + ch * 16); } }
     f32x4 acc[2][8];
 #pragma unroll
     for (int dt = 0; dt < 2; ++dt)
 #pragma unroll
         for (int et = 0; et < 8; ++et) acc[dt][et] = (f32x4){0.f, 0.f, 0.f, 0.f};
-    const LAS unsigned char* KT = lds + L_KT; const LAS unsigned char* V = lds + L_V;
 #pragma unroll
     for (int ks = 0; ks < 4; ++ks) { const int row = 32 * ks + 8 * g + q;
-        bf16x8 X[2];
+        bf16x8 X[2], Y[8];
 #pragma unroll
         for (int dt = 0; dt < 2; ++dt) X[dt] = cat8(tr_read(KT + row * PQ + (32 * wdb + 16 * dt + 4 * p) * 2), tr_read(KT + (row + 4) * PQ + (32 * wdb + 16 * dt + 4 * p) * 2));
 #pragma unroll
-        for (int et = 0; et < 8; ++et) { const bf16x8 Y = cat8(tr_read(V + row * PV + (128 * we + 16 * et + 4 * p) * 2), tr_read(V + (row + 4) * PV + (128 * we + 16 * et + 4 * p) * 2));
-            acc[0][et] = mfma16(X[0], Y, acc[0][et]); acc[1][et] = mfma16(X[1], Y, acc[1][et]); } }
-#pragma unroll
-    for (int dt = 0; dt < 2; ++dt)
-#pragma unroll
-        for (int et = 0; et < 8; ++et) { const int e = 128 * we + 16 * et + li, d0 = 32 * wdb + 16 * dt + 4 * g; *(f32x4*)(DS + ((size_t)unit * 256 + e) * 128 + d0) = acc[dt][et]; }
+        for (int et = 0; et < 8; ++et) Y[et] = cat8(tr_read(V + row * PV + (128 * we + 16 * et + 4 * p) * 2), tr_read(V + (row + 4) * PV + (128 * we + 16 * et + 4 * p) * 2));
+#pragma unroll
+        for (int et = 0; et < 8; ++et) { acc[0][et] = mfma16(X[0], Y[et], acc[0][et]); acc[1][et] = mfma16(X[1], Y[et], acc[1][et]); } }
+    const LAS float* DECL = (const LAS float*)(lds + L_DF);
+#pragma unroll
+    for (int dt = 0; dt < 2; ++dt) { const int d0 = 32 * wdb + 16 * dt + 4 * g; const f32x4 dc = *(const LAS f32x4*)(DECL + d0);
+#pragma unroll
+        for (int et = 0; et < 8; ++et) { const int e = 128 * we + 16 * et + li; const f32x4 v = acc[dt][et] * dc; u32x2 w; w.x = pg8::cvt_pk_bf16(v[0], v[1]); w.y = pg8::cvt_pk_bf16(v[2], v[3]); *(u32x2*)(DS + ((size_t)unit * 256 + e) * 128 + d0) = w; } }
     __syncthreads();
 }
 __device__ __forceinline__ int gla_chain_cid(int s, int b, int dir) { return dir ? (s < 2 ? 128 + 2 * b + (1 - s) : 32 * b + 31 - (s - 2)) : (s < 2 ? 128 + 2 * b + s : 32 * b + (s - 2)); }
-__device__ __forceinline__ void gla_g2_item(const float* DS, const float* DEC, bf16* SP, int item) {
+__device__ __forceinline__ void gla_g2_item(const bf16* DS, const float* DEC, bf16* SP, int item) {
     const int chain = item >> 13, ed = item & 8191, b = chain >> 3, h = (chain >> 1) & 3, dir = chain & 1, e = ed >> 5, d0 = (ed & 31) * 4;
     f32x4 S = {0.f, 0.f, 0.f, 0.f};
 #pragma unroll 2
     for (int s = 0; s < 34; ++s) { const int cid = gla_chain_cid(s, b, dir), unit = (cid * 4 + h) * 2 + dir; const size_t off = ((size_t)unit * 256 + e) * 128 + d0;
-        const f32x4 dec = *(const f32x4*)(DEC + (size_t)unit * 128 + d0), ds = *(const f32x4*)(DS + off);
+        const f32x4 dec = *(const f32x4*)(DEC + (size_t)unit * 128 + d0); const u32x2 dw = *(const u32x2*)(DS + off);
+        const f32x4 ds = {__uint_as_float(dw.x << 16), __uint_as_float(dw.x & 0xffff0000u), __uint_as_float(dw.y << 16), __uint_as_float(dw.y & 0xffff0000u)};
         u32x2 w; w.x = pk2(S[0], S[1]); w.y = pk2(S[2], S[3]); *(u32x2*)(SP + off) = w;
         S = dec * S + ds; }
 }
-__device__ __forceinline__ void gla_g3_unit(const bf16* P, const float* wd2f, const float* bdf, const float* wd2b, const float* bdb, const bf16* SP, const float* out_g, bf16* CAT,
-                                            int cid, int h, LAS unsigned char* lds, int tid, int lane, int wave) {
+__device__ __forceinline__ void qk_issue(const bf16* QKG, int unit, u32x4 (&r)[8], int tid) {
+#pragma unroll
+    for (int i = 0; i < 8; ++i) r[i] = *(const u32x4*)(QKG + (size_t)unit * 32768 + (size_t)(tid + 512 * i) * 8);
+}
+__device__ __forceinline__ void qk_park(const u32x4 (&r)[8], LAS unsigned char* lds, int tid) {
+#pragma unroll
+    for (int i = 0; i < 8; ++i) { const int idx = tid + 512 * i; *(LAS u32x4*)(lds + L_QT + (idx >> 4) * PQ + (idx & 15) * 16) = r[i]; }
+}
+__device__ __forceinline__ void gla_g3_unit(const bf16* P, const bf16* QKG, const bf16* SP, const float* out_g, bf16* CAT, int cid, int h, LAS unsigned char* lds, int tid, int lane, int wave) {
     asm volatile("" : "+v"(tid));
-    load_v_tile(P, cid, h, lds + L_V, tid);
     const int w = wave; (void)lane;
     const LAS unsigned char* QT = lds + L_QT; const LAS unsigned char* KT = lds + L_KT; LAS unsigned char* ST = lds + L_ST; const LAS unsigned char* V = lds + L_V;
+    static_assert(L_KT == L_QT + 128 * PQ, "q~ and k~ tiles are adjacent");
+    { u32x4 vr[8], qk[8]; v_tile_issue(P, cid, h, vr, tid); qk_issue(QKG, (cid * 4 + h) * 2, qk, tid); v_tile_park(vr, lds + L_V, tid); qk_park(qk, lds, tid); }
+    __syncthreads();
     f32x4 o[16];
 #pragma unroll
     for (int et = 0; et < 16; ++et) o[et] = (f32x4){0.f, 0.f, 0.f, 0.f};
+    u32x4 qk1[8];
 #pragma unroll
     for (int dir = 0; dir < 2; ++dir) {
         const int unit = (cid * 4 + h) * 2 + dir;
-        gla_prep<1>(P, dir ? wd2b : wd2f, dir ? bdb : bdf, nullptr, cid, h, dir, lds, tid);
-        __syncthreads();
         int t2 = tid; asm volatile("" : "+v"(t2));
         const int g = (t2 >> 4) & 3, li = t2 & 15, q = li >> 2, p = li & 3;
         u32x4 sp[8];
@@ -518,12 +536,25 @@
             f32x4 s0 = {0.f, 0.f, 0.f, 0.f}, s1 = {0.f, 0.f, 0.f, 0.f};
             const int t0 = 2 * kp, t1 = 2 * kp + 1;
             const bool a0 = dir ? (t0 >= w) : (t0 <= w), a1 = dir ? (t1 >= w) : (t1 <= w);
-            if (a0) {
-#pragma unroll
-                for (int ks = 0; ks < 4; ++ks) s0 = mfma16(*(const LAS bf16x8*)(KT + (16 * t0 + li) * PQ + (32 * ks + 8 * g) * 2), Yq[ks], s0); }
-            if (a1) {
-#pragma unroll
-                for (int ks = 0; ks < 4; ++ks) s1 = mfma16(*(const LAS bf16x8*)(KT + (16 * t1 + li) * PQ + (32 * ks + 8 * g) * 2), Yq[ks], s1); }
+            if (a0 && a1) {
+                bf16x8 K0[4], K1[4];
+#pragma unroll
+                for (int ks = 0; ks < 4; ++ks) { K0[ks] = *(const LAS bf16x8*)(KT + (16 * t0 + li) * PQ + (32 * ks + 8 * g) * 2); K1[ks] = *(const LAS bf16x8*)(KT + (16 * t1 + li) * PQ + (32 * ks + 8 * g) * 2); }
+#pragma unroll
+                for (int ks = 0; ks < 4; ++ks) { s0 = mfma16(K0[ks], Yq[ks], s0); s1 = mfma16(K1[ks], Yq[ks], s1); }
+            } else if (a0) {
+                bf16x8 K0[4];
+#pragma unroll
+                for (int ks = 0; ks < 4; ++ks) K0[ks] = *(const LAS bf16x8*)(KT + (16 * t0 + li) * PQ + (32 * ks + 8 * g) * 2);
+#pragma unroll
+                for (int ks = 0; ks < 4; ++ks) s0 = mfma16(K0[ks], Yq[ks], s0);
+            } else if (a1) {
+                bf16x8 K1[4];
+#pragma unroll
+                for (int ks = 0; ks < 4; ++ks) K1[ks] = *(const LAS bf16x8*)(KT + (16 * t1 + li) * PQ + (32 * ks + 8 * g) * 2);
+#pragma unroll
+                for (int ks = 0; ks < 4; ++ks) s1 = mfma16(K1[ks], Yq[ks], s1);
+            }
             if (t0 == w) {
 #pragma unroll
                 for (int r = 0; r < 4; ++r) { const bool keep = dir ? (4 * g + r >= li) : (4 * g + r <= li); s0[r] = keep ? s0[r] : 0.f; } }
@@ -538,18 +569,32 @@
             const bool act = dir ? (2 * kp + 1 >= w) : (2 * kp <= w);
             if (act) {
 #pragma unroll
-                for (int et = 0; et < 16; ++et) { const bf16x8 Xv = cat8(tr_read(V + (32 * kp + 4 * g + q) * PV + (16 * et + 4 * p) * 2), tr_read(V + (32 * kp + 16 + 4 * g + q) * PV + (16 * et + 4 * p) * 2));
-                    o[et] = mfma16(Xv, Pf[kp], o[et]); } }
+                for (int hf = 0; hf < 2; ++hf) {
+                    bf16x8 Xv[8];
+#pragma unroll
+                    for (int i = 0; i < 8; ++i) { const int et = 8 * hf + i; Xv[i] = cat8(tr_read(V + (32 * kp + 4 * g + q) * PV + (16 * et + 4 * p) * 2), tr_read(V + (32 * kp + 16 + 4 * g + q) * PV + (16 * et + 4 * p) * 2)); }
+#pragma unroll
+                    for (int i = 0; i < 8; ++i) o[8 * hf + i] = mfma16(Xv[i], Pf[kp], o[8 * hf + i]);
+                }
+            }
         }
         __syncthreads();
 #pragma unroll
         for (int i = 0; i < 8; ++i) { const int idx = tid + 512 * i; *(LAS u32x4*)(ST + (idx >> 4) * PQ + (idx & 15) * 16) = sp[i]; }
+        if (dir == 0) qk_issue(QKG, unit + 1, qk1, tid);
         __syncthreads();
 #pragma unroll
-        for (int et = 0; et < 16; ++et)
-#pragma unroll
-            for (int ks = 0; ks < 4; ++ks) o[et] = mfma16(*(const LAS bf16x8*)(ST + (16 * et + li) * PQ + (32 * ks + 8 * g) * 2), Yq[ks], o[et]);
+        for (int ks = 0; ks < 4; ++ks)
+#pragma unroll
+            for (int hf = 0; hf < 2; ++hf) {
+                bf16x8 Xs[8];
+#pragma unroll
+                for (int i = 0; i < 8; ++i) Xs[i] = *(const LAS bf16x8*)(ST + (16 * (8 * hf + i) + li) * PQ + (32 * ks + 8 * g) * 2);
+#pragma unroll
+                for (int i = 0; i < 8; ++i) o[8 * hf + i] = mfma16(Xs[i], Yq[ks], o[8 * hf + i]);
+            }
         __syncthreads();
+        if (dir == 0) { qk_park(qk1, lds, tid); __syncthreads(); }
     }
     int t3 = tid; asm volatile("" : "+v"(t3));
     const int g = (t3 >> 4) & 3, li = t3 & 15;
@@ -569,6 +614,14 @@
 __device__ __forceinline__ void gmlp_unit_fast(const bf16* P, bf16* CAT, const float* ln_g, const float* ln_b, const bf16* WSB, const float* bs, int cid, int h, LAS unsigned char* lds, int tid, int wave) {
     asm volatile("" : "+v"(tid));
     LAS unsigned char* VL = lds;
+    const int g = (tid >> 4) & 3, li = tid & 15, q = li >> 2, p = li & 3, w = wave;
+    const size_t row = (size_t)cid * CH + 16 * w + li;
+    bf16x8 Yw[4]; u32x2 uw[8];
+#pragma unroll
+    for (int ks = 0; ks < 4; ++ks) Yw[ks] = *(const bf16x8*)(WSB + ((size_t)(h * CH + 16 * w + li)) * CH + 32 * ks + 8 * g);
+#pragma unroll
+    for (int dt = 0; dt < 8; ++dt) uw[dt] = *(const u32x2*)(P + row * NP + C_U + h * 128 + 16 * dt + 4 * g);
+    const float bsv = bs[h * CH + 16 * w + li];
     { const int j = tid >> 2, qd = tid & 3; const bf16* vp = P + (size_t)(cid * CH + j) * NP + C_V + h * 128 + qd * 32;
       float v[32]; float s = 0.f;
 #pragma unroll
@@ -588,23 +641,20 @@
           o.z = pk2(v[8 * i + 4] * rstd * g1[0] + b1[0], v[8 * i + 5] * rstd * g1[1] + b1[1]); o.w = pk2(v[8 * i + 6] * rstd * g1[2] + b1[2], v[8 * i + 7] * rstd * g1[3] + b1[3]);
           *(LAS u32x4*)(VL + j * PQ + (qd * 32 + 8 * i) * 2) = o; } }
     __syncthreads();
-    int t2 = tid; asm volatile("" : "+v"(t2));
-    const int g = (t2 >> 4) & 3, li = t2 & 15, q = li >> 2, p = li & 3, w = wave;
-    bf16x8 Yw[4];
-#pragma unroll
-    for (int ks = 0; ks < 4; ++ks) Yw[ks] = *(const bf16x8*)(WSB + ((size_t)(h * CH + 16 * w + li)) * CH + 32 * ks + 8 * g);
     f32x4 acc[8];
 #pragma unroll
     for (int dt = 0; dt < 8; ++dt) acc[dt] = (f32x4){0.f, 0.f, 0.f, 0.f};
 #pragma unroll
-    for (int ks = 0; ks < 4; ++ks)
-#pragma unroll
-        for (int dt = 0; dt < 8; ++dt) { const bf16x8 X = cat8(tr_read(VL + (32 * ks + 8 * g + q) * PQ + (16 * dt + 4 * p) * 2), tr_read(VL + (32 * ks + 8 * g + q + 4) * PQ + (16 * dt + 4 * p) * 2));
-            acc[dt] = mfma16(X, Yw[ks], acc[dt]); }
-    const size_t row = (size_t)cid * CH + 16 * w + li; const float bsv = bs[h * CH + 16 * w + li];
-#pragma unroll
-    for (int dt = 0; dt < 8; ++dt) { const int c0 = h * 128 + 16 * dt + 4 * g; const u32x2 uw = *(const u32x2*)(P + row * NP + C_U + c0);
-        const float u0 = __uint_as_float(uw.x << 16), u1 = __uint_as_float(uw.x & 0xffff0000u), u2 = __uint_as_float(uw.y << 16), u3 = __uint_as_float(uw.y & 0xffff0000u);
+    for (int ks = 0; ks < 4; ++ks) {
+        bf16x8 X[8];
+#pragma unroll
+        for (int dt = 0; dt < 8; ++dt) X[dt] = cat8(tr_read(VL + (32 * ks + 8 * g + q) * PQ + (16 * dt + 4 * p) * 2), tr_read(VL + (32 * ks + 8 * g + q + 4) * PQ + (16 * dt + 4 * p) * 2));
+#pragma unroll
+        for (int dt = 0; dt < 8; ++dt) acc[dt] = mfma16(X[dt], Yw[ks], acc[dt]);
+    }
+#pragma unroll
+    for (int dt = 0; dt < 8; ++dt) { const int c0 = h * 128 + 16 * dt + 4 * g;
+        const float u0 = __uint_as_float(uw[dt].x << 16), u1 = __uint_as_float(uw[dt].x & 0xffff0000u), u2 = __uint_as_float(uw[dt].y << 16), u3 = __uint_as_float(uw[dt].y & 0xffff0000u);
         u32x2 ow; ow.x = pk2(u0 * (acc[dt][0] + bsv), u1 * (acc[dt][1] + bsv)); ow.y = pk2(u2 * (acc[dt][2] + bsv), u3 * (acc[dt][3] + bsv));
         *(u32x2*)(CAT + row * D + c0) = ow; }
     __syncthreads();
@@ -613,6 +663,10 @@
 constexpr int NPH = 2 + 9 * NL;
 struct Args { const float* in[23]; float* out; unsigned char* ws; int ph_lo, ph_hi, li, pad; };
 
+#ifndef DUP_MASK
+#define DUP_MASK 0
+#endif
+#define REP(bit) for (int rep_ = 0; rep_ < (((DUP_MASK) >> (bit)) & 1) + 1; ++rep_)
 #define IN(k) (lo <= (k) && (k) < hi)
 #define PHASE_IDS() int tid = tid0; asm volatile("" : "+v"(tid)); const int lane = tid & 63, wave = __builtin_amdgcn_readfirstlane(tid >> 6), gw = bid * 8 + wave, ngw = G * 8; (void)lane; (void)gw; (void)ngw
 #define SEAM(k) do { if (IN(k) && IN((k) + 1)) xcd_barrier(bar); } while (0)
@@ -624,42 +678,42 @@
     const float* wd2f = a.in[15]; const float* bdf = a.in[16]; const float* wd2b = a.in[17]; const float* bdb = a.in[18];
     const float* out_g = a.in[19];
     float* MOD = (float*)(ws + WS_MOD); bf16* WIN = (bf16*)(ws + WS_WIN); bf16* WOUT = (bf16*)(ws + WS_WOUT); bf16* WFI = (bf16*)(ws + WS_WFI); bf16* WFO = (bf16*)(ws + WS_WFO);
-    float* X = (float*)(ws + WS_X); bf16* H = (bf16*)(ws + WS_H); bf16* P = (bf16*)(ws + WS_P); bf16* CAT = (bf16*)(ws + WS_CAT); float* Y = (float*)(ws + WS_Y); bf16* HID = (bf16*)(ws + WS_HID);
-    float* DS = (float*)(ws + WS_DS); bf16* SP = (bf16*)(ws + WS_SP); float* DEC = (float*)(ws + WS_DEC); bf16* WSB = (bf16*)(ws + WS_WSB);
+    float* X = (float*)(ws + WS_X); bf16* H = (bf16*)(ws + WS_H); bf16* P = (bf16*)(ws + WS_P); bf16* CAT = (bf16*)(ws + WS_CAT); bf16* Y = (bf16*)(ws + WS_Y); bf16* HID = (bf16*)(ws + WS_HID);
+    bf16* DS = (bf16*)(ws + WS_DS); bf16* SP = (bf16*)(ws + WS_SP); float* DEC = (float*)(ws + WS_DEC); bf16* WSB = (bf16*)(ws + WS_WSB); bf16* QKG = (bf16*)(ws + WS_QK);
         const int pb = 2 + 9 * l;
         const float* modl = MOD + (size_t)l * 5 * NMOD;
-        if (IN(pb + 0)) { pg8::Gemm g{H, WIN + (size_t)l * NP * D, M, NP, D}; pg8::StaticOrder S; S.init(M, NP, G, bid); pg8::EpiProj E{P, NP, 8};
+        if (IN(pb + 0)) REP(1) { pg8::Gemm g{H, WIN + (size_t)l * NP * D, M, NP, D}; pg8::StaticOrder S; S.init(M, NP, G, bid); pg8::EpiProj E{P, NP, 8};
             pg8::gemm_phase<pg8::EpiProj, pg8::StaticOrder, true, true>(lds, g, S, E); }
         SEAM(pb + 0);
-        if (IN(pb + 1)) { PHASE_IDS();
+        if (IN(pb + 1)) REP(2) { PHASE_IDS();
             for (int u = bid; u < NCHUNK * 8; u += G)
                 gmlp_unit_fast(P, CAT, ln_g + l * 1024, ln_b + l * 1024, WSB + (size_t)l * 8 * CH * CH, gbs + l * 8 * CH, u >> 3, u & 7, lds, tid, wave);
             for (int u = bid; u < NCHUNK * 8; u += G) { const int dir = u & 1, h = (u >> 1) & 3, cid = u >> 3;
-                gla_g1_unit(P, (dir ? wd2b : wd2f) + l * 16 * 512, (dir ? bdb : bdf) + l * 512, DS, DEC, cid, h, dir, lds, tid, lane, wave); }
+                gla_g1_unit(P, (dir ? wd2b : wd2f) + l * 16 * 512, (dir ? bdb : bdf) + l * 512, DS, DEC, QKG, cid, h, dir, lds, tid, lane, wave); }
         }
         SEAM(pb + 1);
-        if (IN(pb + 2)) { PHASE_IDS();
+        if (IN(pb + 2)) REP(3) { PHASE_IDS();
             for (int it = bid * 512 + tid; it < 32 * 8192; it += G * 512) gla_g2_item(DS, DEC, SP, it);
         }
         SEAM(pb + 2);
-        if (IN(pb + 3)) { PHASE_IDS();
+        if (IN(pb + 3)) REP(4) { PHASE_IDS();
             for (int u = bid; u < NCHUNK * 4; u += G)
-                gla_g3_unit(P, wd2f + l * 16 * 512, bdf + l * 512, wd2b + l * 16 * 512, bdb + l * 512, SP, out_g + l * 1024, CAT, u >> 2, u & 3, lds, tid, lane, wave);
+                gla_g3_unit(P, QKG, SP, out_g + l * 1024, CAT, u >> 2, u & 3, lds, tid, lane, wave);
         }
         SEAM(pb + 3);
-        if (IN(pb + 4)) { pg8::Gemm g{CAT, WOUT + (size_t)l * D * D, M, D, D}; pg8::StaticOrder S; S.init(M, D, G, bid); pg8::EpiF32 E{Y, D};
-            pg8::gemm_phase<pg8::EpiF32, pg8::StaticOrder, true, true>(lds, g, S, E); }
+        if (IN(pb + 4)) REP(5) { pg8::Gemm g{CAT, WOUT + (size_t)l * D * D, M, D, D}; pg8::StaticOrder S; S.init(M, D, G, bid); pg8::EpiProj E{Y, D, 0};
+            pg8::gemm_phase<pg8::EpiProj, pg8::StaticOrder, true, true>(lds, g, S, E); }
         SEAM(pb + 4);
         if (IN(pb + 5)) { PHASE_IDS();
             RowArgs r{}; r.xin_x = l == 0 ? x : nullptr; r.xin_c = l == 0 ? ctx : nullptr; r.Y = Y; r.X = X; r.H = H; r.modA = modl; r.gA = g_post_mix + l * D; r.gB = g_pre_ffn + l * D; r.mode = 1; r.write_h = 1;
             for (int row = gw; row < M; row += ngw) row_pass(r, row, lane);
         }
         SEAM(pb + 5);
-        if (IN(pb + 6)) { pg8::Gemm g{H, WFI + (size_t)l * 2 * FF * D, M, 2 * FF, D}; pg8::StaticOrder S; S.init(M, 2 * FF, G, bid); pg8::EpiSwiglu E{HID, FF};
+        if (IN(pb + 6)) REP(6) { pg8::Gemm g{H, WFI + (size_t)l * 2 * FF * D, M, 2 * FF, D}; pg8::StaticOrder S; S.init(M, 2 * FF, G, bid); pg8::EpiSwiglu E{HID, FF};
             pg8::gemm_phase<pg8::EpiSwiglu, pg8::StaticOrder, true, true>(lds, g, S, E); }
         SEAM(pb + 6);
-        if (IN(pb + 7)) { pg8::Gemm g{HID, WFO + (size_t)l * D * FF, M, D, FF}; pg8::StaticOrder S; S.init(M, D, G, bid); pg8::EpiF32 E{Y, D};
-            pg8::gemm_phase<pg8::EpiF32, pg8::StaticOrder, true, true>(lds, g, S, E); }
+        if (IN(pb + 7)) REP(7) { pg8::Gemm g{HID, WFO + (size_t)l * D * FF, M, D, FF}; pg8::StaticOrder S; S.init(M, D, G, bid); pg8::EpiProj E{Y, D, 0};
+            pg8::gemm_phase<pg8::EpiProj, pg8::StaticOrder, true, true>(lds, g, S, E); }
         SEAM(pb + 7);
         if (IN(pb + 8)) { PHASE_IDS();
             RowArgs r{}; r.Y = Y; r.X = X; r.out = a.out; r.H = H; r.modA = modl; r.modB = modl + 5 * NMOD; r.gA = g_post_ffn + l * D; r.gB = g_pre_mix + (l + 1 < NL ? l + 1 : l) * D; r.mode = 2; r.write_h = (l + 1 < NL); r.to_out = (l + 1 == NL);
@@ -686,10 +740,10 @@
     const float* wd2f = a.in[15]; const float* bdf = a.in[16]; const float* wd2b = a.in[17]; const float* bdb = a.in[18];
     const float* out_g = a.in[19]; const float* w_out = a.in[20]; const float* w_fi = a.in[21]; const float* w_fo = a.in[22];
     float* MOD = (float*)(ws + WS_MOD); bf16* WIN = (bf16*)(ws + WS_WIN); bf16* WOUT = (bf16*)(ws + WS_WOUT); bf16* WFI = (bf16*)(ws + WS_WFI); bf16* WFO = (bf16*)(ws + WS_WFO);
-    float* X = (float*)(ws + WS_X); bf16* H = (bf16*)(ws + WS_H); bf16* P = (bf16*)(ws + WS_P); bf16* CAT = (bf16*)(ws + WS_CAT); float* Y = (float*)(ws + WS_Y); bf16* HID = (bf16*)(ws + WS_HID);
-    float* DS = (float*)(ws + WS_DS); bf16* SP = (bf16*)(ws + WS_SP); float* DEC = (float*)(ws + WS_DEC); bf16* WSB = (bf16*)(ws + WS_WSB);
-
-    if (IN(0)) { PHASE_IDS();
+    float* X = (float*)(ws + WS_X); bf16* H = (bf16*)(ws + WS_H); bf16* P = (bf16*)(ws + WS_P); bf16* CAT = (bf16*)(ws + WS_CAT); bf16* Y = (bf16*)(ws + WS_Y); bf16* HID = (bf16*)(ws + WS_HID);
+    bf16* DS = (bf16*)(ws + WS_DS); bf16* SP = (bf16*)(ws + WS_SP); float* DEC = (float*)(ws + WS_DEC); bf16* WSB = (bf16*)(ws + WS_WSB); bf16* QKG = (bf16*)(ws + WS_QK);
+
+    if (IN(0)) REP(0) { PHASE_IDS();
         LAS float* act = (LAS float*)(lds + 8 * 8448);
         for (int i = tid; i < 5 * D; i += 512) { const int r = i / D, k = i % D; const float v = r < NB ? c[r * D + k] : cctx[k]; act[i] = silu_acc(v); }
         __syncthreads();
```

Result: faster. 8.143 ms (-7.4%).
